# Optimization experiments

Hardware: AMD Instinct MI355X
Metric: run time of the kernel (lower is better)

Reference implementation:

```python
"""Two layers of a conditioned hybrid decoder trunk (causal).

Each layer: macaron half-step SwiGLU FFN -> parallel token mixing (RG-LRU branch,
short gated-conv branch, multi-head latent attention branch, all fed by one combined
input projection, each mapped to D_MODEL, merged by per-channel sigmoid gates, then one
output projection) -> macaron half-step SwiGLU FFN. Every sub-layer is pre-RMSNorm with
adaLN shift/scale/gate from a per-sequence conditioning vector c. One final RMSNorm.

Inputs:  x (BATCH, SEQ, D_MODEL) f32, c (BATCH, D_MODEL) f32, positions (BATCH, SEQ) int32,
         per-layer parameters stacked on a leading DEPTH axis.
Output:  (BATCH, SEQ, D_MODEL).
"""
import jax, jax.numpy as jnp
from jax import lax

D_MODEL = 2048
BATCH = 8
SEQ = 2048
DEPTH = 2

LRU_WIDTH = 1024
LRU_BLOCKS = 8
LRU_BLOCK = LRU_WIDTH // LRU_BLOCKS
LRU_CONV = 4
LRU_C = 8.0
SC_WIDTH = 1024
SC_CONV = 3
N_HEADS = 16
QK_NOPE = 128
QK_ROPE = 64
V_HEAD = 128
KV_RANK = 512
ROPE_THETA = 10000.0
Q_BLOCK = 128
N_BRANCH = 3
D_FF = 5632
N_MOD = 9
EPS = 1e-6
IN_WIDTH = 2 * LRU_WIDTH + 3 * SC_WIDTH + N_HEADS * (QK_NOPE + QK_ROPE) + KV_RANK + QK_ROPE + N_BRANCH * D_MODEL


def _in_sizes():
    return (LRU_WIDTH, LRU_WIDTH, SC_WIDTH, SC_WIDTH, SC_WIDTH,
            N_HEADS * (QK_NOPE + QK_ROPE), KV_RANK, QK_ROPE, N_BRANCH * D_MODEL)


def _split_last(x, sizes):
    idx, acc = [], 0
    for s in sizes[:-1]:
        acc += s
        idx.append(acc)
    return jnp.split(x, idx, axis=-1)


def rmsnorm(x, g):
    xf = x.astype(jnp.float32)
    y = xf * lax.rsqrt(jnp.mean(xf * xf, axis=-1, keepdims=True) + EPS)
    return (y * g.astype(jnp.float32)).astype(x.dtype)


def modulate(h, shift, scale):
    return h * (1 + scale[:, None, :]) + shift[:, None, :]


def causal_depthwise_conv(x, w):
    K, C = w.shape
    return lax.conv_general_dilated(
        x, w[:, None, :].astype(x.dtype), window_strides=(1,), padding=[(K - 1, 0)],
        dimension_numbers=('NWC', 'WIO', 'NWC'), feature_group_count=C)


def swiglu(h, w13, w2):
    g, u = jnp.split(h @ w13, 2, axis=-1)
    return (jax.nn.silu(g) * u) @ w2


def rope_angles(positions):
    half = QK_ROPE // 2
    inv = ROPE_THETA ** (-jnp.arange(half, dtype=jnp.float32) / half)
    ang = positions.astype(jnp.float32)[..., None] * inv
    return jnp.cos(ang), jnp.sin(ang)


def apply_rope(x, cos, sin):
    x1, x2 = jnp.split(x.astype(jnp.float32), 2, axis=-1)
    return jnp.concatenate([x1 * cos - x2 * sin, x2 * cos + x1 * sin], axis=-1).astype(x.dtype)


def rg_lru(x, wa, ba, wx, bx, lam):
    B, S, _ = x.shape
    xb = x.reshape(B, S, LRU_BLOCKS, LRU_BLOCK)
    r = jax.nn.sigmoid(jnp.einsum('bsgi,gij->bsgj', xb, wa).reshape(B, S, LRU_WIDTH) + ba)
    i = jax.nn.sigmoid(jnp.einsum('bsgi,gij->bsgj', xb, wx).reshape(B, S, LRU_WIDTH) + bx)
    log_a = (-LRU_C * jax.nn.softplus(-lam.astype(jnp.float32))) * r.astype(jnp.float32)
    a = jnp.exp(log_a)
    b = jnp.sqrt(-jnp.expm1(2.0 * log_a)) * (i * x).astype(jnp.float32)

    def combine(left, right):
        a1, b1 = left
        a2, b2 = right
        return a1 * a2, a2 * b1 + b2

    _, h = lax.associative_scan(combine, (a, b), axis=1)
    return h.astype(x.dtype)


def mla_attention(q, kv_lat, k_pe, positions, kv_norm_g, w_ukv):
    B, S, _ = q.shape
    q = q.reshape(B, S, N_HEADS, QK_NOPE + QK_ROPE)
    q_nope, q_pe = q[..., :QK_NOPE], q[..., QK_NOPE:]
    cos, sin = rope_angles(positions)
    q_pe = apply_rope(q_pe, cos[:, :, None, :], sin[:, :, None, :])
    k_pe = apply_rope(k_pe, cos, sin)
    kv = (rmsnorm(kv_lat, kv_norm_g) @ w_ukv).reshape(B, S, N_HEADS, QK_NOPE + V_HEAD)
    k_nope, v = kv[..., :QK_NOPE], kv[..., QK_NOPE:]
    scale = (QK_NOPE + QK_ROPE) ** -0.5
    outs = []
    for blk in range(S // Q_BLOCK):
        q0 = blk * Q_BLOCK
        kend = q0 + Q_BLOCK
        s = (jnp.einsum('bqhd,bkhd->bhqk', q_nope[:, q0:kend], k_nope[:, :kend])
             + jnp.einsum('bqhr,bkr->bhqk', q_pe[:, q0:kend], k_pe[:, :kend]))
        s = s.astype(jnp.float32) * scale
        mask = jnp.arange(kend)[None, :] <= (q0 + jnp.arange(Q_BLOCK))[:, None]
        s = jnp.where(mask, s, -jnp.inf)
        p = jax.nn.softmax(s, axis=-1).astype(v.dtype)
        outs.append(jnp.einsum('bhqk,bkhd->bqhd', p, v[:, :kend]))
    return jnp.concatenate(outs, axis=1).reshape(B, S, N_HEADS * V_HEAD)


def hybrid_layer(x, mod, positions, norm_g, ffn_w13, ffn_w2, w_in, lru_conv_w, lru_conv_b,
                 lru_wa, lru_ba, lru_wx, lru_bx, lru_lambda, lru_out, sc_conv_w, sc_out,
                 mla_kv_norm_g, mla_w_ukv, mla_out, w_o):
    sh1, sc1, g1, shm, scm, gm, sh2, sc2, g2 = jnp.split(mod, N_MOD, axis=-1)
    B, S, _ = x.shape

    h = modulate(rmsnorm(x, norm_g[0]), sh1, sc1)
    x = x + 0.5 * g1[:, None, :] * swiglu(h, ffn_w13[0], ffn_w2[0])

    h = modulate(rmsnorm(x, norm_g[1]), shm, scm)
    (lru_x, lru_gate, sc_b, sc_c, sc_x, q, kv_lat, k_pe, gate_logits) = _split_last(h @ w_in, _in_sizes())

    xr = causal_depthwise_conv(lru_x, lru_conv_w) + lru_conv_b
    y_lru = (rg_lru(xr, lru_wa, lru_ba, lru_wx, lru_bx, lru_lambda) * jax.nn.gelu(lru_gate)) @ lru_out

    y_sc = (sc_b * causal_depthwise_conv(sc_c * sc_x, sc_conv_w)) @ sc_out

    y_mla = mla_attention(q, kv_lat, k_pe, positions, mla_kv_norm_g, mla_w_ukv) @ mla_out

    gates = jax.nn.sigmoid(gate_logits.reshape(B, S, N_BRANCH, D_MODEL))
    merged = gates[:, :, 0] * y_lru + gates[:, :, 1] * y_sc + gates[:, :, 2] * y_mla
    x = x + gm[:, None, :] * (merged @ w_o)

    h = modulate(rmsnorm(x, norm_g[2]), sh2, sc2)
    x = x + 0.5 * g2[:, None, :] * swiglu(h, ffn_w13[1], ffn_w2[1])
    return x


def _dense(key, shape, fan_in, gain=1.0):
    return jax.random.normal(key, shape, jnp.float32) * (gain * fan_in ** -0.5)


def setup_inputs(seed: int = 0) -> dict:
    key = jax.random.key(seed)
    ks = jax.random.split(key, 24)
    L = DEPTH
    x = jax.random.normal(ks[0], (BATCH, SEQ, D_MODEL), jnp.float32)
    c = jax.random.normal(ks[1], (BATCH, D_MODEL), jnp.float32)
    positions = jnp.broadcast_to(jnp.arange(SEQ, dtype=jnp.int32)[None, :], (BATCH, SEQ))
    ada_w = _dense(ks[2], (L, D_MODEL, N_MOD * D_MODEL), D_MODEL, 0.5)
    ada_b = 0.02 * jax.random.normal(ks[3], (L, N_MOD * D_MODEL), jnp.float32)
    norm_g = 1.0 + 0.1 * jax.random.normal(ks[4], (L, 3, D_MODEL), jnp.float32)
    ffn_w13 = _dense(ks[5], (L, 2, D_MODEL, 2 * D_FF), D_MODEL)
    ffn_w2 = _dense(ks[6], (L, 2, D_FF, D_MODEL), D_FF)
    w_in = _dense(ks[7], (L, D_MODEL, IN_WIDTH), D_MODEL)
    lru_conv_w = _dense(ks[8], (L, LRU_CONV, LRU_WIDTH), LRU_CONV)
    lru_conv_b = 0.02 * jax.random.normal(ks[9], (L, LRU_WIDTH), jnp.float32)
    lru_wa = _dense(ks[10], (L, LRU_BLOCKS, LRU_BLOCK, LRU_BLOCK), LRU_BLOCK)
    lru_ba = 0.02 * jax.random.normal(ks[11], (L, LRU_WIDTH), jnp.float32)
    lru_wx = _dense(ks[12], (L, LRU_BLOCKS, LRU_BLOCK, LRU_BLOCK), LRU_BLOCK)
    lru_bx = 0.02 * jax.random.normal(ks[13], (L, LRU_WIDTH), jnp.float32)
    u = jax.random.uniform(ks[14], (L, LRU_WIDTH), jnp.float32, 0.9, 0.999)
    a0 = u ** (1.0 / LRU_C)
    lru_lambda = jnp.log(a0) - jnp.log1p(-a0)
    lru_out = _dense(ks[15], (L, LRU_WIDTH, D_MODEL), LRU_WIDTH)
    sc_conv_w = _dense(ks[16], (L, SC_CONV, SC_WIDTH), SC_CONV)
    sc_out = _dense(ks[17], (L, SC_WIDTH, D_MODEL), SC_WIDTH)
    mla_kv_norm_g = 1.0 + 0.1 * jax.random.normal(ks[18], (L, KV_RANK), jnp.float32)
    mla_w_ukv = _dense(ks[19], (L, KV_RANK, N_HEADS * (QK_NOPE + V_HEAD)), KV_RANK)
    mla_out = _dense(ks[20], (L, N_HEADS * V_HEAD, D_MODEL), N_HEADS * V_HEAD)
    w_o = _dense(ks[21], (L, D_MODEL, D_MODEL), D_MODEL)
    final_norm_g = 1.0 + 0.1 * jax.random.normal(ks[22], (D_MODEL,), jnp.float32)
    return {"x": x, "c": c, "positions": positions, "ada_w": ada_w, "ada_b": ada_b,
            "norm_g": norm_g, "ffn_w13": ffn_w13, "ffn_w2": ffn_w2, "w_in": w_in,
            "lru_conv_w": lru_conv_w, "lru_conv_b": lru_conv_b, "lru_wa": lru_wa,
            "lru_ba": lru_ba, "lru_wx": lru_wx, "lru_bx": lru_bx, "lru_lambda": lru_lambda,
            "lru_out": lru_out, "sc_conv_w": sc_conv_w, "sc_out": sc_out,
            "mla_kv_norm_g": mla_kv_norm_g, "mla_w_ukv": mla_w_ukv, "mla_out": mla_out,
            "w_o": w_o, "final_norm_g": final_norm_g}


def reference(x, c, positions, ada_w, ada_b, norm_g, ffn_w13, ffn_w2, w_in, lru_conv_w,
              lru_conv_b, lru_wa, lru_ba, lru_wx, lru_bx, lru_lambda, lru_out, sc_conv_w,
              sc_out, mla_kv_norm_g, mla_w_ukv, mla_out, w_o, final_norm_g):
    c_act = jax.nn.silu(c)
    for l in range(DEPTH):
        mod = c_act @ ada_w[l] + ada_b[l]
        x = hybrid_layer(x, mod, positions, norm_g[l], ffn_w13[l], ffn_w2[l], w_in[l],
                         lru_conv_w[l], lru_conv_b[l], lru_wa[l], lru_ba[l], lru_wx[l],
                         lru_bx[l], lru_lambda[l], lru_out[l], sc_conv_w[l], sc_out[l],
                         mla_kv_norm_g[l], mla_w_ukv[l], mla_out[l], w_o[l])
    return rmsnorm(x, final_norm_g)
```

## Files before the change

### kernel.hip

```cpp
#include <hip/hip_runtime.h>
#include <cstdio>
#include <cstdint>
#define MK_N_LAUNCHES 1
#ifndef G1_BF16
#define G1_BF16 1
#endif
#ifndef GATES_U8
#define GATES_U8 1
#endif
namespace pg8 {
#define PG8_LAS __attribute__((address_space(3)))
typedef unsigned short bf16_t;
typedef short bf16x8 __attribute__((ext_vector_type(8)));
typedef float f32x4 __attribute__((ext_vector_type(4)));
typedef unsigned u32x4 __attribute__((ext_vector_type(4)));
typedef int v4i_t __attribute__((ext_vector_type(4)));
typedef int v8i_t __attribute__((ext_vector_type(8)));
constexpr int BM = 256, BK = 64, HALF = 128, HTB = HALF * BK * 2  , STAGE_BYTES = 8 * HTB, NXCD = 8, WGM = 8;

__host__ __device__ __forceinline__ int lds_byte(int r, int c) { const int st = (r >> 4) * 2 + (c >> 5), rr = r & 15, cc = c & 31, ob = rr * 64 + cc * 2; return st * 1024 + (ob ^ (((ob >> 9) & 1) << 5)); }
__host__ __device__ __forceinline__ void stage_rc(int b, int& R, int& C) { const int st = b / 1024, sb = b % 1024, swz = sb ^ (((sb >> 9) & 1) << 5); R = (st >> 1) * 16 + swz / 64; C = (st & 1) * 32 + (swz % 64) / 2; }
__host__ __device__ __forceinline__ int perm32(int rho) { const int n = rho >> 4, i = rho & 15; return 8 * (i >> 2) + 4 * n + (i & 3); }

template <class E> struct has_mid { static constexpr bool value = false; };
struct Unit { int pm, pn; };
struct Gemm { const bf16_t* A; const bf16_t* Bt; int M, N, K; int ld = 0; };

struct StaticOrder {
    int nM, nN, nwg, G, c;
    __host__ __device__ void init(int M, int N, int G_, int c_) { nM = M / BM; nN = N / BM; nwg = nM * nN; G = G_; c = c_; }
    __host__ __device__ bool next(int i, Unit& u) const {
        const long L = (long)i * G + c; if (L >= nwg) return false;
        int wgid = (int)L; { const int q = nwg / NXCD, r = nwg % NXCD, xcd = wgid % NXCD, off = wgid / NXCD; wgid = (xcd < r ? xcd * (q + 1) : r * (q + 1) + (xcd - r) * q) + off; }
        const int nig = WGM * nN, gid = wgid / nig, fm = gid * WGM, gsz = (nM - fm) < WGM ? (nM - fm) : WGM;
        u.pm = fm + ((wgid % nig) % gsz); u.pn = (wgid % nig) / gsz; return true;
    }
    __device__ __forceinline__ void a_ready(const Unit&) const {}
    __device__ __forceinline__ void done(const Unit&) const {}
};

__device__ __forceinline__ unsigned cvt_pk_bf16(float lo, float hi) { unsigned r; asm volatile("v_cvt_pk_bf16_f32 %0, %1, %2" : "=v"(r) : "v"(lo), "v"(hi)); return r; }
typedef float f32x2 __attribute__((ext_vector_type(2)));
struct PanelOrder {
    int G, c;
    __host__ __device__ void init(int G_, int c_) { G = G_; c = c_; }
    __host__ __device__ bool next(int i, Unit& u) const { const long L = (long)i * G + c; if (L >= 512) return false; const int x = (int)(L & 7), j = (int)(L >> 3); u.pm = 8 * x + (j >> 3); u.pn = j & 7; return true; }
    __device__ __forceinline__ void a_ready(const Unit&) const {}
    __device__ __forceinline__ void done(const Unit&) const {}
};
typedef unsigned u32x2 __attribute__((ext_vector_type(2)));
__device__ __forceinline__ float fast_sigmoid(float x) { return __builtin_amdgcn_rcpf(1.0f + __builtin_amdgcn_exp2f(-1.4426950408889634f * x)); }
__device__ __forceinline__ float gelu_tanh(float x) { return x * fast_sigmoid(1.5957691216057308f * (x + 0.044715f * x * x * x)); }
__device__ __forceinline__ u32x4 pack8_bf16(const f32x4 a, const f32x4 b) { u32x4 w; w.x = cvt_pk_bf16(a[0], a[1]); w.y = cvt_pk_bf16(a[2], a[3]); w.z = cvt_pk_bf16(b[0], b[1]); w.w = cvt_pk_bf16(b[2], b[3]); return w; }
__device__ __forceinline__ void unpack8_bf16(const u32x4 w, f32x4& a, f32x4& b) {
    a[0] = __uint_as_float(w.x << 16); a[1] = __uint_as_float(w.x & 0xffff0000u); a[2] = __uint_as_float(w.y << 16); a[3] = __uint_as_float(w.y & 0xffff0000u);
    b[0] = __uint_as_float(w.z << 16); b[1] = __uint_as_float(w.z & 0xffff0000u); b[2] = __uint_as_float(w.w << 16); b[3] = __uint_as_float(w.w & 0xffff0000u); }

struct EpiNull {
    static constexpr bool PERM = true, AFTER_DRAIN = false; float* sink;
    __device__ __forceinline__ void operator()(f32x4 (&acc)[2][2][4][2], const Unit& u, int wr, int wc, int fr, int fq) const {
        float t = 0.f;
#pragma unroll
        for (int ai = 0; ai < 2; ++ai)
#pragma unroll
            for (int bj = 0; bj < 2; ++bj)
#pragma unroll
                for (int m = 0; m < 4; ++m)
#pragma unroll
                    for (int n = 0; n < 2; ++n) t += acc[ai][bj][m][n][0] + acc[ai][bj][m][n][3];
        if (t == 123456.75f) sink[0] = t; }
};
typedef unsigned long long ssq_t;
typedef int i32x4 __attribute__((ext_vector_type(4)));
__device__ __forceinline__ ssq_t ssq_enc(float t) { return (ssq_t)(t * 16777216.0f); }
__device__ __forceinline__ float ssq_dec(ssq_t v) { return (float)(unsigned)(v >> 32) * 256.0f + (float)(unsigned)v * (1.0f / 16777216.0f); }
__device__ __forceinline__ void ssq_add(ssq_t* p, float t) { atomicAdd(p, ssq_enc(t)); }
constexpr float CB_ENC = 1048576.0f, CB_DEC = 1.0f / 1048576.0f;
__device__ __forceinline__ f32x4 cb_ld4(const int* p) { return __builtin_convertvector(*(const i32x4*)p, f32x4) * CB_DEC; }
__device__ __forceinline__ float sat8(float x) { return __builtin_amdgcn_fmed3f(x, -448.0f, 448.0f); }
__device__ __forceinline__ u32x2 pack8_fp8(const f32x4 a, const f32x4 b) {
    unsigned w0 = 0, w1 = 0; w0 = __builtin_amdgcn_cvt_pk_fp8_f32(sat8(a[0]), sat8(a[1]), w0, false); w0 = __builtin_amdgcn_cvt_pk_fp8_f32(sat8(a[2]), sat8(a[3]), w0, true);
    w1 = __builtin_amdgcn_cvt_pk_fp8_f32(sat8(b[0]), sat8(b[1]), w1, false); w1 = __builtin_amdgcn_cvt_pk_fp8_f32(sat8(b[2]), sat8(b[3]), w1, true); return (u32x2){w0, w1}; }
constexpr float ACT8_SC = 8.0f;
template <bool TILED, bool O8 = false> struct EpiSwiglu {
    static constexpr bool PERM = true, AFTER_DRAIN = false;
    bf16_t* O; int ldc; const ssq_t* ssq; const int* cb; int cbstride; float eps; float dsc;
    __device__ __forceinline__ void operator()(f32x4 (&acc)[2][2][4][2], const Unit& u, int wr, int wc, int fr, int fq) const {
        const int row0 = u.pm * BM + wr * 64 + fr, lc = wc * 32 + 8 * fq, col0 = u.pn * HALF + lc;
        const int* cbp = cb + (size_t)(u.pm >> 3) * cbstride + u.pn * BM + lc;
        f32x4 cv[2][2];
#pragma unroll
        for (int bj = 0; bj < 2; ++bj)
#pragma unroll
            for (int n = 0; n < 2; ++n) cv[bj][n] = cb_ld4(cbp + bj * HALF + 4 * n);
#pragma unroll
        for (int ai = 0; ai < 2; ++ai)
#pragma unroll
            for (int m = 0; m < 4; ++m) { const int row = row0 + ai * HALF + m * 16;
                bf16_t* rowp = TILED ? O + ((size_t)u.pm * (ldc / 64) + 2 * u.pn + (wc >> 1)) * (BM * 64) + (size_t)(row - u.pm * BM) * 64 + (wc & 1) * 32 + 8 * fq
                                    : O + (size_t)row * ldc + col0;
                const float ri = __builtin_amdgcn_rsqf(ssq_dec(ssq[row]) * (1.0f / 2048.0f) + eps) * dsc;
                f32x4 r0, r1;
#pragma unroll
                for (int e = 0; e < 4; ++e) { const float g0 = acc[ai][0][m][0][e] * ri + cv[0][0][e], g1 = acc[ai][0][m][1][e] * ri + cv[0][1][e];
                    r0[e] = g0 * fast_sigmoid(g0) * (acc[ai][1][m][0][e] * ri + cv[1][0][e]); r1[e] = g1 * fast_sigmoid(g1) * (acc[ai][1][m][1][e] * ri + cv[1][1][e]); }
                if constexpr (O8) *(u32x2*)((unsigned char*)O + (size_t)row * ldc + col0) = pack8_fp8(r0 * ACT8_SC, r1 * ACT8_SC);
                else *(u32x4*)rowp = pack8_bf16(r0, r1); }
    }
};
typedef _Float16 f16_t;
__device__ __forceinline__ float h_lo(unsigned w) { return (float)__builtin_bit_cast(_Float16, (unsigned short)(w & 0xffffu)); }
__device__ __forceinline__ float h_hi(unsigned w) { return (float)__builtin_bit_cast(_Float16, (unsigned short)(w >> 16)); }
__device__ __forceinline__ void unpack8_f16(const u32x4 w, f32x4& a, f32x4& b) {
    const unsigned w0 = w[0], w1 = w[1], w2 = w[2], w3 = w[3];
    a[0] = h_lo(w0); a[1] = h_hi(w0); a[2] = h_lo(w1); a[3] = h_hi(w1); b[0] = h_lo(w2); b[1] = h_hi(w2); b[2] = h_lo(w3); b[3] = h_hi(w3); }
__device__ __forceinline__ unsigned pk2_f16(float lo, float hi) {
    const unsigned short l = __builtin_bit_cast(unsigned short, (_Float16)__builtin_fminf(__builtin_fmaxf(lo, -65504.f), 65504.f)), h = __builtin_bit_cast(unsigned short, (_Float16)__builtin_fminf(__builtin_fmaxf(hi, -65504.f), 65504.f));
    return (unsigned)l | ((unsigned)h << 16); }
__device__ __forceinline__ u32x4 pack8_f16(const f32x4 a, const f32x4 b) { u32x4 w; w[0] = pk2_f16(a[0], a[1]); w[1] = pk2_f16(a[2], a[3]); w[2] = pk2_f16(b[0], b[1]); w[3] = pk2_f16(b[2], b[3]); return w; }
template <bool NEXT, bool F8 = false> struct EpiResid {
    static constexpr bool PERM = true, AFTER_DRAIN = false;
    bf16_t* X; const float* gate; bf16_t* An; const float* gn; const float* scn; ssq_t* ssqn; unsigned char* A8; int gstride; float s;
    __device__ __forceinline__ void operator()(f32x4 (&acc)[2][2][4][2], const Unit& u, int wr, int wc, int fr, int fq) const {
        const int row0 = u.pm * BM + wr * 64 + fr, col0 = u.pn * BM + wc * 32 + 8 * fq;
        const unsigned cofs = (unsigned)((u.pm >> 3) * gstride + col0);
        const unsigned e0 = (unsigned)row0 * 2048u + (unsigned)col0;
#pragma unroll
        for (int ah = 0; ah < 4; ++ah) { const int ai = ah >> 1, mb = (ah & 1) * 2; u32x4 xw[2][2];
#pragma unroll
            for (int mm = 0; mm < 2; ++mm)
#pragma unroll
                for (int bj = 0; bj < 2; ++bj) xw[mm][bj] = *(const u32x4*)(X + (size_t)(e0 + (unsigned)(ai * HALF + (mb + mm) * 16) * 2048u + bj * HALF));
            float ss[2] = {0.f, 0.f};
#pragma unroll
            for (int bj = 0; bj < 2; ++bj) { f32x4 gv[2], nv[2];
#pragma unroll
                for (int n = 0; n < 2; ++n) { gv[n] = *(const f32x4*)(gate + (size_t)(cofs + bj * HALF + 4 * n)) * s;
                    if (NEXT) nv[n] = *(const f32x4*)(gn + (size_t)(unsigned)(col0 + bj * HALF + 4 * n)) * (*(const f32x4*)(scn + (size_t)(cofs + bj * HALF + 4 * n)) + 1.0f); }
#pragma unroll
                for (int mm = 0; mm < 2; ++mm) { const int m = mb + mm; const unsigned off = e0 + (unsigned)(ai * HALF + m * 16) * 2048u + bj * HALF;
                    f32x4 a, b; unpack8_f16(xw[mm][bj], a, b); a += gv[0] * acc[ai][bj][m][0]; b += gv[1] * acc[ai][bj][m][1];
                    *(u32x4*)(X + (size_t)off) = pack8_f16(a, b);
                    if (NEXT) { ss[mm] += ((a[0] * a[0] + a[1] * a[1]) + (a[2] * a[2] + a[3] * a[3])) + ((b[0] * b[0] + b[1] * b[1]) + (b[2] * b[2] + b[3] * b[3]));
                        const f32x4 an = a * nv[0], bn = b * nv[1]; *(u32x4*)(An + (size_t)off) = pack8_bf16(an, bn);
                        if (F8) *(u32x2*)(A8 + (size_t)off) = pack8_fp8(an, bn); } } }
            if (NEXT) {
#pragma unroll
                for (int mm = 0; mm < 2; ++mm) { float t = ss[mm]; t += __shfl_xor(t, 16); t += __shfl_xor(t, 32); if (fq == 0) ssq_add(ssqn + row0 + ai * HALF + (mb + mm) * 16, t); } }
            asm volatile("" ::: "memory"); }
    }
};
template <int MODE, bool QF8> struct EpiWin {
    static constexpr bool PERM = true, AFTER_DRAIN = false;
    bf16_t *LRUX, *LRUG, *SCB, *SCC, *SCX, *Q, *KVLAT, *GATES, *KPE; ssq_t* ssq; const ssq_t* ssqn; const int* cb; int cbstride; float eps;
    __device__ __forceinline__ void operator()(f32x4 (&acc)[2][2][4][2], const Unit& u, int wr, int wc, int fr, int fq) const {
        const int t = u.pn; bf16_t* base; int pitch, cbs, act = 0;
        if (MODE == 0) { const int tq = QF8 ? 20 : 32;
            if (t < 4) { base = LRUX; pitch = 1024; cbs = 256 * t; }
            else if (t < 8) { base = LRUG; pitch = 1024; cbs = 256 * (t - 4); act = 1; }
            else if (t < 12) { base = SCB; pitch = 1024; cbs = 256 * (t - 8); }
            else if (t < 16) { base = SCC; pitch = 1024; cbs = 256 * (t - 12); }
            else if (t < 20) { base = SCX; pitch = 1024; cbs = 256 * (t - 16); }
            else if (t < tq) { base = Q; pitch = 3072; cbs = 256 * (t - 20); }
            else if (t < tq + 2) { base = KVLAT; pitch = 512; cbs = 256 * (t - tq); act = 3; }
            else if (!G1_BF16 || t == tq + 2) { base = KPE; pitch = 64; cbs = 0; act = 4; }
            else { base = GATES; pitch = 6144; cbs = 2048 + 256 * (t - (tq + 3)); act = 2; }
        } else if (MODE == 2) {
            if (t < 4) { base = LRUX; pitch = 1024; cbs = 256 * t; }
            else if (t < 8) { base = LRUG; pitch = 1024; cbs = 256 * (t - 4); act = 1; }
            else if (t < 12) { base = SCB; pitch = 1024; cbs = 256 * (t - 8); }
            else if (t < 16) { base = SCC; pitch = 1024; cbs = 256 * (t - 12); }
            else if (t < 20) { base = SCX; pitch = 1024; cbs = 256 * (t - 16); }
            else if (t < 32) { base = Q; pitch = 3072; cbs = 256 * (t - 20); }
            else if (t < 34) { base = KVLAT; pitch = 512; cbs = 256 * (t - 32); act = 3; }
            else if (t < 58) { base = GATES; pitch = 6144; cbs = 256 * (t - 34); act = 2; }
            else { base = KPE; pitch = 64; cbs = 0; act = 4; }
        } else { const int tg = QF8 ? 12 : 0;
            if (t < tg) { base = Q; pitch = 3072; cbs = 256 * t; }
            else { base = GATES; pitch = 6144; cbs = 256 * (t - tg) + ((G1_BF16 && t >= tg + 8) ? 2048 : 0); act = 2; }
        }
        const float dsc = MODE >= 1 ? (1.0f / 64.0f) : 1.0f;
        const int row0 = u.pm * BM + wr * 64 + fr;
        bf16_t* p0 = base + (size_t)row0 * pitch + cbs + wc * 32 + 8 * fq;
        const size_t rstep = (size_t)16 * pitch;
        const int* cbp = cb + (size_t)(u.pm >> 3) * cbstride + (MODE == 1 ? (QF8 ? (G1_BF16 ? 7936 : 5888) : 8960) : 0) + u.pn * BM + wc * 32 + 8 * fq;
        if (act == 4) {
            if (wc < 2) { f32x4 cv[1][2]; cv[0][0] = cb_ld4(cbp); cv[0][1] = cb_ld4(cbp + 4);
#pragma unroll
                for (int ai = 0; ai < 2; ++ai)
#pragma unroll
                    for (int m = 0; m < 4; ++m) { const float ri = __builtin_amdgcn_rsqf(ssq_dec(ssqn[row0 + ai * HALF + m * 16]) * (1.0f / 2048.0f) + eps) * dsc;
                        *(u32x4*)(p0 + (size_t)(ai * 8 + m) * rstep) = pack8_bf16(acc[ai][0][m][0] * ri + cv[0][0], acc[ai][0][m][1] * ri + cv[0][1]); }
            }
            return;
        }
        f32x4 cv[2][2];
#pragma unroll
        for (int bj = 0; bj < 2; ++bj)
#pragma unroll
            for (int n = 0; n < 2; ++n) cv[bj][n] = cb_ld4(cbp + bj * HALF + 4 * n);
#pragma unroll
        for (int ai = 0; ai < 2; ++ai)
#pragma unroll
            for (int m = 0; m < 4; ++m) { bf16_t* rowp = p0 + (size_t)(ai * 8 + m) * rstep;
                const float ri = __builtin_amdgcn_rsqf(ssq_dec(ssqn[row0 + ai * HALF + m * 16]) * (1.0f / 2048.0f) + eps) * dsc;
                f32x4 v[2][2];
#pragma unroll
                for (int bj = 0; bj < 2; ++bj)
#pragma unroll
                    for (int n = 0; n < 2; ++n) v[bj][n] = acc[ai][bj][m][n] * ri + cv[bj][n];
                if (act == 1) {
#pragma unroll
                    for (int bj = 0; bj < 2; ++bj)
#pragma unroll
                        for (int n = 0; n < 2; ++n)
#pragma unroll
                            for (int e = 0; e < 4; ++e) v[bj][n][e] = gelu_tanh(v[bj][n][e]);
                } else if (act == 2) {
#pragma unroll
                    for (int bj = 0; bj < 2; ++bj)
#pragma unroll
                        for (int n = 0; n < 2; ++n)
#pragma unroll
                            for (int e = 0; e < 4; ++e) v[bj][n][e] = fast_sigmoid(v[bj][n][e]);
                } else if (act == 3) { float s = 0.f;
#pragma unroll
                    for (int bj = 0; bj < 2; ++bj)
#pragma unroll
                        for (int n = 0; n < 2; ++n) { const f32x4 x = v[bj][n]; s += (x[0] * x[0] + x[1] * x[1]) + (x[2] * x[2] + x[3] * x[3]); }
                    s += __shfl_xor(s, 16); s += __shfl_xor(s, 32);
                    if (fq == 0) ssq_add(ssq + row0 + ai * HALF + m * 16, s); }
                if (GATES_U8 && act == 2) { unsigned char* r8 = (unsigned char*)base + (size_t)(row0 + ai * HALF + m * 16) * pitch + cbs + wc * 32 + 8 * fq;
#pragma unroll
                    for (int bj = 0; bj < 2; ++bj) { unsigned w0 = 0u, w1 = 0u;
#pragma unroll
                        for (int e = 0; e < 4; ++e) { w0 = __builtin_amdgcn_cvt_pk_u8_f32(v[bj][0][e] * 255.0f, e, w0); w1 = __builtin_amdgcn_cvt_pk_u8_f32(v[bj][1][e] * 255.0f, e, w1); }
                        *(u32x2*)(r8 + bj * HALF) = (u32x2){w0, w1}; } }
                else { *(u32x4*)rowp = pack8_bf16(v[0][0], v[0][1]); *(u32x4*)(rowp + HALF) = pack8_bf16(v[1][0], v[1][1]); }
                asm volatile("" ::: "memory"); }
    }
};
struct EpiKV {
    static constexpr bool PERM = true, AFTER_DRAIN = false;
    bf16_t *KN, *V; const ssq_t* ssq; float eps;
    __device__ __forceinline__ void operator()(f32x4 (&acc)[2][2][4][2], const Unit& u, int wr, int wc, int fr, int fq) const {
        const int row0 = u.pm * BM + wr * 64 + fr, col0 = u.pn * HALF + wc * 32 + 8 * fq;
#pragma unroll
        for (int ai = 0; ai < 2; ++ai)
#pragma unroll
            for (int m = 0; m < 4; ++m) { const int row = row0 + ai * HALF + m * 16; const float ri = __builtin_amdgcn_rsqf(ssq_dec(ssq[row]) * (1.0f / 512.0f) + eps);
                *(u32x4*)(KN + (size_t)row * 2048 + col0) = pack8_bf16(acc[ai][0][m][0] * ri, acc[ai][0][m][1] * ri);
                *(u32x4*)(V + (size_t)row * 2048 + col0) = pack8_bf16(acc[ai][1][m][0] * ri, acc[ai][1][m][1] * ri); }
    }
};
struct EpiMerge3 {
    static constexpr bool PERM = true, AFTER_DRAIN = false;
    bf16_t* Mg; const unsigned char* G; int gp;
    static __device__ __forceinline__ void un8(const u32x2 w, f32x4& a, f32x4& b) {
        a[0] = __builtin_fmaxf((float)(w[0] & 0xffu), 0.00390625f); a[1] = __builtin_fmaxf((float)((w[0] >> 8) & 0xffu), 0.00390625f); a[2] = __builtin_fmaxf((float)((w[0] >> 16) & 0xffu), 0.00390625f); a[3] = __builtin_fmaxf((float)(w[0] >> 24), 0.00390625f);
        b[0] = __builtin_fmaxf((float)(w[1] & 0xffu), 0.00390625f); b[1] = __builtin_fmaxf((float)((w[1] >> 8) & 0xffu), 0.00390625f); b[2] = __builtin_fmaxf((float)((w[1] >> 16) & 0xffu), 0.00390625f); b[3] = __builtin_fmaxf((float)(w[1] >> 24), 0.00390625f); }
    static __device__ __forceinline__ f32x4 rcp4(f32x4 g) { f32x4 r; r[0] = __builtin_amdgcn_rcpf(g[0]); r[1] = __builtin_amdgcn_rcpf(g[1]); r[2] = __builtin_amdgcn_rcpf(g[2]); r[3] = __builtin_amdgcn_rcpf(g[3]); return r; }
    __device__ __forceinline__ bool mid_at(int t) const { return t == 16 || t == 32; }
    __device__ __forceinline__ void mid(f32x4 (&acc)[2][2][4][2], const Unit& u, int wr, int wc, int fr, int fq, int t) const {
        const int row0 = u.pm * BM + wr * 64 + fr, col0 = u.pn * BM + wc * 32 + 8 * fq + (t == 16 ? 0 : 2048);
        const unsigned char* g0p = G + (size_t)row0 * gp + col0;
#pragma unroll
        for (int ai = 0; ai < 2; ++ai) { u32x2 nw[4][2], dw[4][2];
#pragma unroll
            for (int m = 0; m < 4; ++m)
#pragma unroll
                for (int bj = 0; bj < 2; ++bj) { const size_t ro = (size_t)(ai * HALF + m * 16);
                    nw[m][bj] = *(const u32x2*)(g0p + ro * gp + bj * HALF); dw[m][bj] = *(const u32x2*)(g0p + ro * gp + bj * HALF + 2048); }
#pragma unroll
            for (int m = 0; m < 4; ++m)
#pragma unroll
                for (int bj = 0; bj < 2; ++bj) { f32x4 n0, n1, d0, d1; un8(nw[m][bj], n0, n1); un8(dw[m][bj], d0, d1);
                    acc[ai][bj][m][0] *= n0 * rcp4(d0); acc[ai][bj][m][1] *= n1 * rcp4(d1); }
            asm volatile("" ::: "memory"); }
    }
    __device__ __forceinline__ void operator()(f32x4 (&acc)[2][2][4][2], const Unit& u, int wr, int wc, int fr, int fq) const {
        const int row0 = u.pm * BM + wr * 64 + fr, col0 = u.pn * BM + wc * 32 + 8 * fq;
        const unsigned char* g0p = G + (size_t)row0 * gp + col0 + 4096; bf16_t* m0p = Mg + (size_t)row0 * 2048 + col0;
#pragma unroll
        for (int ai = 0; ai < 2; ++ai) { u32x2 gw[4][2];
#pragma unroll
            for (int m = 0; m < 4; ++m)
#pragma unroll
                for (int bj = 0; bj < 2; ++bj) gw[m][bj] = *(const u32x2*)(g0p + (size_t)(ai * HALF + m * 16) * gp + bj * HALF);
#pragma unroll
            for (int m = 0; m < 4; ++m)
#pragma unroll
                for (int bj = 0; bj < 2; ++bj) { f32x4 g0, g1; un8(gw[m][bj], g0, g1);
                    *(u32x4*)(m0p + (size_t)(ai * HALF + m * 16) * 2048 + bj * HALF) = pack8_bf16(acc[ai][bj][m][0] * (g0 * (1.0f / 255.0f)), acc[ai][bj][m][1] * (g1 * (1.0f / 255.0f))); }
            asm volatile("" ::: "memory"); }
    }
};
template <> struct has_mid<EpiMerge3> { static constexpr bool value = true; };
template <bool FIRST> struct EpiMerge {
    static constexpr bool PERM = true, AFTER_DRAIN = false;
    bf16_t* Mg; const bf16_t* G; int gp;
    __device__ __forceinline__ void operator()(f32x4 (&acc)[2][2][4][2], const Unit& u, int wr, int wc, int fr, int fq) const {
        const int row0 = u.pm * BM + wr * 64 + fr, col0 = u.pn * BM + wc * 32 + 8 * fq;
        const bf16_t* g0p = G + (size_t)row0 * gp + col0; bf16_t* m0p = Mg + (size_t)row0 * 2048 + col0;
#pragma unroll
        for (int ai = 0; ai < 2; ++ai) { u32x4 gw[4][2], mw[4][2];
#pragma unroll
            for (int m = 0; m < 4; ++m)
#pragma unroll
                for (int bj = 0; bj < 2; ++bj) { const size_t ro = (size_t)(ai * HALF + m * 16);
                    gw[m][bj] = *(const u32x4*)(g0p + ro * gp + bj * HALF); if (!FIRST) mw[m][bj] = *(const u32x4*)(m0p + ro * 2048 + bj * HALF); }
#pragma unroll
            for (int m = 0; m < 4; ++m)
#pragma unroll
                for (int bj = 0; bj < 2; ++bj) { const size_t ro = (size_t)(ai * HALF + m * 16);
                    f32x4 g0, g1; unpack8_bf16(gw[m][bj], g0, g1); f32x4 v0 = acc[ai][bj][m][0] * g0, v1 = acc[ai][bj][m][1] * g1;
                    if (!FIRST) { f32x4 m0, m1; unpack8_bf16(mw[m][bj], m0, m1); v0 += m0; v1 += m1; }
                    *(u32x4*)(m0p + ro * 2048 + bj * HALF) = pack8_bf16(v0, v1); }
            asm volatile("" ::: "memory"); }
    }
};
template <bool F> struct FragA_ { bf16x8 v[4][2]; }; template <> struct FragA_<true> { v8i_t v[4]; };
template <bool F> struct FragB_ { bf16x8 v[2][2]; }; template <> struct FragB_<true> { v8i_t v[2]; };
template <class Epi, class Sched, bool ALIGN_EPI = false, bool SP2 = false, bool REVK = false, bool ATILED = false, bool BTILED = false, bool FP8 = false>
__device__ __forceinline__ void gemm_phase(PG8_LAS unsigned char* lds, const Gemm g, const Sched S, const Epi E, int wave_id) {
    unsigned m1_ = ~0u; asm volatile("" : "+s"(m1_)); int tid_ = wave_id * 64 + (int)__builtin_amdgcn_mbcnt_hi(m1_, __builtin_amdgcn_mbcnt_lo(m1_, 0u)); asm volatile("" : "+v"(tid_));
    const int tid = tid_, wid = __builtin_amdgcn_readfirstlane(tid >> 6), lane = tid & 63, wr = wid >> 2, wc = wid & 3, fr = lane & 15, fq = lane >> 4;
    const int K = g.K, nt = K / BK, LD = g.ld ? g.ld : K;
    unsigned voffA[2], voffB[2];
#pragma unroll
    for (int i = 0; i < 2; ++i) { int R, C; stage_rc(tid * 16 + i * 8192, R, C); const int Rb = Epi::PERM ? ((R & ~31) + perm32(R & 31)) : R;
        voffA[i] = ATILED ? (unsigned)(R * BK + C) * 2u : (unsigned)(R * LD + C) * 2u; voffB[i] = BTILED ? (unsigned)(Rb * BK + C) * 2u : (unsigned)(Rb * LD + C) * 2u; }
    const size_t kstep = REVK ? (size_t)0 - (size_t)(BK * 2) : (size_t)(BK * 2), kbase = REVK ? (size_t)(K - BK) * 2 : (size_t)0;
    const size_t hstep = (size_t)HALF * LD * 2;
    const size_t kstepB = BTILED ? (size_t)(BM * BK * 2) : kstep, hstepB = BTILED ? (size_t)(HALF * BK * 2) : hstep;
    const size_t kstepA = ATILED ? (size_t)(BM * BK * 2) : kstep, hstepA = ATILED ? (size_t)(HALF * BK * 2) : hstep;
    const size_t tstep = 2 * hstep;
    const unsigned ldsw = (unsigned)wid * 1024u;
    const int aoff = lds_byte(wr * 64 + fr, fq * 8), boff = lds_byte(wc * 32 + fr, fq * 8);
#define PG8_SA(b, h) (((b) * 2 + (h)) * HTB)
#define PG8_SB(b, h) ((4 + (b) * 2 + (h)) * HTB)
#define PG8_STAGE(bufoff, gbase, voff) do { _Pragma("unroll") for (int _i = 0; _i < 2; ++_i) \
        __builtin_amdgcn_global_load_lds((const unsigned*)((const char*)(gbase) + (voff)[_i]), (PG8_LAS unsigned*)(lds + (bufoff) + ldsw + _i * 8192), 16, 0, 0); } while (0)
#define PG8_LDA(dst, b, h) do { if constexpr (FP8) { _Pragma("unroll") for (int m = 0; m < 4; ++m) { const v4i_t lo_ = *(const PG8_LAS v4i_t*)(lds + PG8_SA(b, h) + aoff + m * 2048), hi_ = *(const PG8_LAS v4i_t*)(lds + PG8_SA(b, h) + aoff + m * 2048 + 1024); dst.v[m] = __builtin_shufflevector(lo_, hi_, 0, 1, 2, 3, 4, 5, 6, 7); } } \
        else { _Pragma("unroll") for (int m = 0; m < 4; ++m) _Pragma("unroll") for (int k = 0; k < 2; ++k) dst.v[m][k] = *(const PG8_LAS bf16x8*)(lds + PG8_SA(b, h) + aoff + m * 2048 + k * 1024); } } while (0)
#define PG8_LDB(dst, b, h) do { if constexpr (FP8) { _Pragma("unroll") for (int n = 0; n < 2; ++n) { const v4i_t lo_ = *(const PG8_LAS v4i_t*)(lds + PG8_SB(b, h) + boff + n * 2048), hi_ = *(const PG8_LAS v4i_t*)(lds + PG8_SB(b, h) + boff + n * 2048 + 1024); dst.v[n] = __builtin_shufflevector(lo_, hi_, 0, 1, 2, 3, 4, 5, 6, 7); } } \
        else { _Pragma("unroll") for (int n = 0; n < 2; ++n) _Pragma("unroll") for (int k = 0; k < 2; ++k) dst.v[n][k] = *(const PG8_LAS bf16x8*)(lds + PG8_SB(b, h) + boff + n * 2048 + k * 1024); } } while (0)
#define PG8_MMA(ai, bj, At, Bt) do { __builtin_amdgcn_s_setprio(1); \
        if constexpr (FP8) { _Pragma("unroll") for (int m = 0; m < 4; ++m) _Pragma("unroll") for (int n = 0; n < 2; ++n) \
            asm volatile("v_mfma_scale_f32_16x16x128_f8f6f4 %0, %1, %2, %0, %3, %3 op_sel_hi:[0,0,0]" : "+v"(acc[ai][bj][m][n]) : "v"(Bt.v[n]), "v"(At.v[m]), "v"(sc_one)); } \
        else { _Pragma("unroll") for (int m = 0; m < 4; ++m) _Pragma("unroll") for (int n = 0; n < 2; ++n) _Pragma("unroll") for (int k = 0; k < 2; ++k) \
            acc[ai][bj][m][n] = __builtin_amdgcn_mfma_f32_16x16x32_bf16(Bt.v[n][k], At.v[m][k], acc[ai][bj][m][n], 0, 0, 0); } \
        __builtin_amdgcn_s_setprio(0); } while (0)
#define PG8_WAIT_V(n) asm volatile("s_waitcnt vmcnt(" #n ")" ::: "memory")
#define PG8_WAIT_L(n) asm volatile("s_waitcnt lgkmcnt(" #n ")" ::: "memory")
#define PG8_BAR __builtin_amdgcn_s_barrier()
#define PG8_SCHED __builtin_amdgcn_sched_barrier(0)
    Unit cur, nxt; int ui = 0;
    if (!S.next(0, cur)) return;
    f32x4 acc[2][2][4][2];
#pragma unroll
    for (int a = 0; a < 2; ++a)
#pragma unroll
        for (int b = 0; b < 2; ++b)
#pragma unroll
            for (int m = 0; m < 4; ++m)
#pragma unroll
                for (int n = 0; n < 2; ++n) acc[a][b][m][n] = (f32x4){0.f, 0.f, 0.f, 0.f};
    int sc_one = 0x7f7f7f7f; asm volatile("" : "+v"(sc_one));
    FragA_<FP8> At; FragB_<FP8> B0, B1;
    const char* cA = (const char*)g.A + (size_t)cur.pm * tstep + kbase; const char* cB = (const char*)g.Bt + (size_t)cur.pn * tstep + kbase;
    S.a_ready(cur);
    if constexpr (SP2) {
        PG8_STAGE(PG8_SB(0, 0), cB, voffB); PG8_STAGE(PG8_SB(0, 1), cB + hstepB, voffB); PG8_STAGE(PG8_SA(0, 0), cA, voffA); PG8_STAGE(PG8_SA(0, 1), cA + hstepA, voffA);
        if (wr == 1) PG8_BAR;
        PG8_WAIT_V(2); PG8_BAR;
        PG8_STAGE(PG8_SB(1, 0), cB + kstepB, voffB); PG8_STAGE(PG8_SA(1, 0), cA + kstepA, voffA); PG8_STAGE(PG8_SB(1, 1), cB + hstepB + kstepB, voffB);
        PG8_WAIT_V(6); PG8_BAR;
    } else {
        PG8_STAGE(PG8_SB(0, 0), cB, voffB); PG8_STAGE(PG8_SA(0, 0), cA, voffA); PG8_STAGE(PG8_SB(0, 1), cB + hstepB, voffB); PG8_STAGE(PG8_SA(0, 1), cA + hstepA, voffA);
        if (wr == 1) PG8_BAR;
        PG8_WAIT_V(4); PG8_BAR;
        PG8_STAGE(PG8_SB(1, 0), cB + kstepB, voffB); PG8_STAGE(PG8_SA(1, 0), cA + kstepA, voffA); PG8_STAGE(PG8_SB(1, 1), cB + hstepB + kstepB, voffB);
        PG8_WAIT_V(6); PG8_BAR;
    }
    for (;;) {
        const bool has_next = S.next(ui + 1, nxt);
        const char* nA = has_next ? (const char*)g.A + (size_t)nxt.pm * tstep + kbase : cA; const char* nB = has_next ? (const char*)g.Bt + (size_t)nxt.pn * tstep + kbase : cB;
        for (int t = 0; t < nt; t += 2) {
            if constexpr (has_mid<Epi>::value) { if (E.mid_at(t)) { int fr_m = fr, fq_m = fq; asm volatile("" : "+v"(fr_m), "+v"(fq_m)); E.mid(acc, cur, wr, wc, fr_m, fq_m, t); } }
            const bool last = (t == nt - 2);
            const char* a1 = cA + (size_t)(t + 1) * kstepA;
            const char* a2 = last ? nA : cA + (size_t)(t + 2) * kstepA; const char* b2 = last ? nB : cB + (size_t)(t + 2) * kstepB;
            const char* a3 = a2 + kstepA; const char* b3 = b2 + kstepB;
            if (last && has_next) S.a_ready(nxt);
            if constexpr (SP2) {
            PG8_LDB(B0, 0, 0); PG8_LDB(B1, 0, 1); PG8_SCHED; PG8_LDA(At, 0, 0); PG8_STAGE(PG8_SA(1, 1), a1 + hstepA, voffA);
            PG8_WAIT_V(8); PG8_WAIT_L(0); PG8_BAR; PG8_MMA(0, 0, At, B0); PG8_MMA(0, 1, At, B1); PG8_BAR; PG8_SCHED;
            PG8_LDA(At, 0, 1); PG8_STAGE(PG8_SB(0, 0), b2, voffB); PG8_STAGE(PG8_SB(0, 1), b2 + hstepB, voffB); PG8_STAGE(PG8_SA(0, 0), a2, voffA);
            PG8_WAIT_V(8); PG8_WAIT_L(0); PG8_BAR; PG8_MMA(1, 0, At, B0); PG8_MMA(1, 1, At, B1); PG8_BAR; PG8_SCHED;
            PG8_LDB(B0, 1, 0); PG8_LDB(B1, 1, 1); PG8_SCHED; PG8_LDA(At, 1, 0); PG8_STAGE(PG8_SA(0, 1), a2 + hstepA, voffA);
            PG8_WAIT_V(8); PG8_WAIT_L(0); PG8_BAR; PG8_MMA(0, 0, At, B0); PG8_MMA(0, 1, At, B1); PG8_BAR; PG8_SCHED;
            PG8_LDA(At, 1, 1); PG8_STAGE(PG8_SB(1, 0), b3, voffB); PG8_STAGE(PG8_SB(1, 1), b3 + hstepB, voffB); PG8_STAGE(PG8_SA(1, 0), a3, voffA);
            PG8_WAIT_V(8); PG8_WAIT_L(0); PG8_BAR; PG8_MMA(1, 0, At, B0); PG8_MMA(1, 1, At, B1); PG8_BAR; PG8_SCHED;
            } else {
            PG8_LDB(B0, 0, 0); PG8_SCHED; PG8_LDA(At, 0, 0); PG8_STAGE(PG8_SA(1, 1), a1 + hstepA, voffA);
            PG8_WAIT_L(8); PG8_BAR; PG8_WAIT_L(0); PG8_MMA(0, 0, At, B0); PG8_BAR; PG8_SCHED;
            PG8_LDB(B1, 0, 1); PG8_STAGE(PG8_SB(0, 0), b2, voffB);
            PG8_BAR; PG8_WAIT_L(0); PG8_MMA(0, 1, At, B1); PG8_BAR;
            PG8_LDA(At, 0, 1); PG8_STAGE(PG8_SA(0, 0), a2, voffA);
            PG8_BAR; PG8_WAIT_L(0); PG8_MMA(1, 0, At, B0); PG8_BAR; PG8_SCHED;
            PG8_STAGE(PG8_SB(0, 1), b2 + hstepB, voffB);
            PG8_WAIT_V(6); PG8_BAR; PG8_MMA(1, 1, At, B1); PG8_BAR;
            PG8_LDB(B0, 1, 0); PG8_SCHED; PG8_LDA(At, 1, 0); PG8_STAGE(PG8_SA(0, 1), a2 + hstepA, voffA);
            PG8_WAIT_L(8); PG8_BAR; PG8_WAIT_L(0); PG8_MMA(0, 0, At, B0); PG8_BAR; PG8_SCHED;
            PG8_LDB(B1, 1, 1); PG8_STAGE(PG8_SB(1, 0), b3, voffB);
            PG8_BAR; PG8_WAIT_L(0); PG8_MMA(0, 1, At, B1); PG8_BAR;
            PG8_LDA(At, 1, 1); PG8_STAGE(PG8_SA(1, 0), a3, voffA);
            PG8_BAR; PG8_WAIT_L(0); PG8_MMA(1, 0, At, B0); PG8_BAR; PG8_SCHED;
            PG8_STAGE(PG8_SB(1, 1), b3 + hstepB, voffB);
            PG8_WAIT_V(6); PG8_BAR; PG8_MMA(1, 1, At, B1); PG8_BAR;
            }
        }
        if constexpr (FP8) { asm volatile("s_nop 15\n\ts_nop 15\n\ts_nop 15\n\ts_nop 15\n\ts_nop 15" ::: "memory"); }
        if constexpr (ALIGN_EPI) { if (wr == 0) PG8_BAR; }
        if constexpr (!Epi::AFTER_DRAIN) { int fr_e = fr, fq_e = fq; asm volatile("" : "+v"(fr_e), "+v"(fq_e));
            E(acc, cur, wr, wc, fr_e, fq_e); S.done(cur); }
        if (!has_next) break;
#pragma unroll
        for (int a = 0; a < 2; ++a)
#pragma unroll
            for (int b = 0; b < 2; ++b)
#pragma unroll
                for (int m = 0; m < 4; ++m)
#pragma unroll
                    for (int n = 0; n < 2; ++n) acc[a][b][m][n] = (f32x4){0.f, 0.f, 0.f, 0.f};
        cur = nxt; cA = nA; cB = nB; ++ui;
        if constexpr (ALIGN_EPI) { if (wr == 1) PG8_BAR; }
    }
    PG8_WAIT_V(0);
    if constexpr (!ALIGN_EPI) { if (wr == 0) PG8_BAR; }
    PG8_BAR;
    if constexpr (Epi::AFTER_DRAIN) { E.fused(acc, cur, wr, wc, fr, fq, lds, wid, lane); S.done(cur); }
#undef PG8_SA
#undef PG8_SB
#undef PG8_STAGE
#undef PG8_LDA
#undef PG8_LDB
#undef PG8_MMA
#undef PG8_WAIT_V
#undef PG8_WAIT_L
#undef PG8_BAR
#undef PG8_SCHED
}
}
namespace att {
#define ATT_LAS __attribute__((address_space(3)))
typedef unsigned short bf16;
typedef short bf16x8 __attribute__((ext_vector_type(8)));
typedef short s16x4 __attribute__((ext_vector_type(4)));
typedef float f32x16 __attribute__((ext_vector_type(16)));
typedef float f32x4 __attribute__((ext_vector_type(4)));
typedef unsigned u32x4 __attribute__((ext_vector_type(4)));
constexpr int NW = 8, QBLK = 32, KVBLK = 64, QB = NW * QBLK;
constexpr int SEQ = 2048, NH = 16, QPITCH = 3072, KPITCH = 2048, PEPITCH = 64, OPITCH = 4096  , QHEAD = 192;
constexpr float SCALE = 0.07216878364870322f;
constexpr float THR = 8.f;
constexpr int SHM_V = 16384, SHM_KN = 16384, SHM_KP = 8192;
constexpr int OFF_V = 0, OFF_KN = 3 * SHM_V, OFF_KP = OFF_KN + 2 * SHM_KN, OFF_WS = OFF_KP + 2 * SHM_KP, LDS_BYTES = OFF_WS + NW * 64 * 4;
#define ATT_KSWZ(row, colB) ((row) * 256 + ((colB) ^ (((row) & 7) << 4)))
#define ATT_KPSWZ(row, ch) ((row) * 128 + ((((ch) ^ (((row) >> 1) & 7))) << 4))
#define ATT_SBAR() __builtin_amdgcn_sched_barrier(0)
__device__ __forceinline__ int v_st(int k, int c) { const int kk = (k & ~0xC) | ((k & 4) << 1) | ((k & 8) >> 1); return ((kk >> 3) * 4 + (c >> 5)) * 512 + ((kk & 7) * 32 + (c & 31)) * 2; }
__device__ __forceinline__ int v_rd_base(int lane) { return ((lane & 3) << 3) | (((lane >> 2) & 3) << 6) | (((lane >> 4) & 1) << 5) | (((lane >> 5) & 1) << 8); }
constexpr int v_rd_off(int d0, int ks, int half) { return d0 * 512 + ks * 4096 + half * 2048; }
__device__ __forceinline__ int crow(int r, int hi) { return (r & 3) + 8 * (r >> 2) + 4 * hi; }
__device__ __forceinline__ unsigned cvtpk(float lo, float hi) { unsigned r; asm volatile("v_cvt_pk_bf16_f32 %0, %1, %2" : "=v"(r) : "v"(lo), "v"(hi)); return r; }
__device__ __forceinline__ void mask_tile(f32x16& p0, f32x16& p1, int dq) {
    const float NEG = -__builtin_inff();
#pragma unroll
    for (int r = 0; r < 16; ++r) { const int c = (r & 3) + 8 * (r >> 2); if (dq - c < 0) p0[r] = NEG; if (dq - c - 32 < 0) p1[r] = NEG; }
}
__device__ __forceinline__ void partialSM(f32x16& p0, f32x16& p1, float& m_reg, float& mn, float& alpha) {
    float pmax = p0[0];
#pragma unroll
    for (int r = 1; r < 16; ++r) pmax = fmaxf(pmax, p0[r]);
#pragma unroll
    for (int r = 0; r < 16; ++r) pmax = fmaxf(pmax, p1[r]);
    { auto rr = __builtin_amdgcn_permlane32_swap(__float_as_uint(pmax), __float_as_uint(pmax), false, false); pmax = fmaxf(__uint_as_float(rr[0]), __uint_as_float(rr[1])); }
    constexpr float C2 = 1.4426950408889634f * SCALE;
    if (__builtin_expect(__all((pmax - m_reg) * SCALE <= THR), 1)) { mn = m_reg; alpha = 1.f; }
    else { mn = fmaxf(m_reg, pmax); alpha = __builtin_amdgcn_exp2f((m_reg - mn) * C2); m_reg = mn; }
    const float mnL = -mn * C2;
#pragma unroll
    for (int r = 0; r < 16; ++r) p0[r] = fmaf(p0[r], C2, mnL);
#pragma unroll
    for (int r = 0; r < 16; ++r) p1[r] = fmaf(p1[r], C2, mnL);
#pragma unroll
    for (int r = 0; r < 16; ++r) p0[r] = __builtin_amdgcn_exp2f(p0[r]);
}
__device__ __forceinline__ void finishSM(f32x16& p0, f32x16& p1, float alpha, float& l_reg, bf16x8& pa0, bf16x8& pa1, bf16x8& pa2, bf16x8& pa3) {
#pragma unroll
    for (int r = 0; r < 16; ++r) p1[r] = __builtin_amdgcn_exp2f(p1[r]);
    float ps = 0;
#pragma unroll
    for (int r = 0; r < 16; ++r) ps += p0[r];
#pragma unroll
    for (int r = 0; r < 16; ++r) ps += p1[r];
    { auto rr = __builtin_amdgcn_permlane32_swap(__float_as_uint(ps), __float_as_uint(ps), false, false); ps = __uint_as_float(rr[0]) + __uint_as_float(rr[1]); }
    l_reg = l_reg * alpha + ps;
#define ATT_PK4(P, B_, OUT) do { unsigned a0 = cvtpk(P[B_+0], P[B_+1]), a1 = cvtpk(P[B_+2], P[B_+3]);                          \
        unsigned b0 = cvtpk(P[B_+4], P[B_+5]), b1 = cvtpk(P[B_+6], P[B_+7]);                                             \
        auto r0 = __builtin_amdgcn_permlane32_swap(a0, b0, false, false); auto r1 = __builtin_amdgcn_permlane32_swap(a1, b1, false, false); \
        u32x4 w = {r0[0], r1[0], r0[1], r1[1]}; OUT = __builtin_bit_cast(bf16x8, w); } while (0)
    ATT_PK4(p0, 0, pa0); ATT_PK4(p0, 8, pa1); ATT_PK4(p1, 0, pa2); ATT_PK4(p1, 8, pa3);
#undef ATT_PK4
}
__device__ __forceinline__ void qkt(f32x16& p0, f32x16& p1, ATT_LAS const char* lds, int kbuf, int r32, int hi, const bf16x8* qr) {
    p0 = f32x16{}; p1 = f32x16{};
    ATT_LAS const char* kb[4];
#pragma unroll
    for (int dd = 0; dd < 4; ++dd) kb[dd] = lds + OFF_KN + kbuf * SHM_KN + ATT_KSWZ(r32, (dd * 16 + hi * 8) * 2);
#pragma unroll
    for (int d0 = 0; d0 < 8; ++d0) { ATT_LAS const char* a = kb[d0 & 3] + (d0 >> 2) * 128;
        const bf16x8 b0 = *(ATT_LAS const bf16x8*)a;
        const bf16x8 b1 = *(ATT_LAS const bf16x8*)(a + 32 * 256);
        p0 = __builtin_amdgcn_mfma_f32_32x32x16_bf16(b0, qr[d0], p0, 0, 0, 0);
        p1 = __builtin_amdgcn_mfma_f32_32x32x16_bf16(b1, qr[d0], p1, 0, 0, 0); }
#pragma unroll
    for (int d1 = 0; d1 < 4; ++d1) { ATT_LAS const char* a = lds + OFF_KP + kbuf * SHM_KP + ATT_KPSWZ(r32, 2 * d1 + hi);
        const bf16x8 b0 = *(ATT_LAS const bf16x8*)a;
        const bf16x8 b1 = *(ATT_LAS const bf16x8*)(a + 32 * 128);
        p0 = __builtin_amdgcn_mfma_f32_32x32x16_bf16(b0, qr[8 + d1], p0, 0, 0, 0);
        p1 = __builtin_amdgcn_mfma_f32_32x32x16_bf16(b1, qr[8 + d1], p1, 0, 0, 0); }
}
__device__ __forceinline__ void pv_tile(f32x16* o, int vb0, bf16x8 pa0, bf16x8 pa1, bf16x8 pa2, bf16x8 pa3) {
#define ATT_TRRD(dst, off) asm volatile("ds_read_b64_tr_b16 %0, %1 offset:%2" : "=&v"(dst) : "v"(vb0), "i"(off) : "memory")
#define ATT_PV_RD(S, d0) do { constexpr int b_ = OFF_V + v_rd_off(d0, 0, 0); \
        ATT_TRRD(S##l0, b_); ATT_TRRD(S##h0, b_ + 2048); ATT_TRRD(S##l1, b_ + 4096); ATT_TRRD(S##h1, b_ + 6144); ATT_TRRD(S##l2, b_ + 8192); ATT_TRRD(S##h2, b_ + 10240); ATT_TRRD(S##l3, b_ + 12288); ATT_TRRD(S##h3, b_ + 14336); } while (0)
#define ATT_PV_MM(S, d0) do { \
        o[d0] = __builtin_amdgcn_mfma_f32_32x32x16_bf16(pa0, (bf16x8){S##l0[0], S##l0[1], S##l0[2], S##l0[3], S##h0[0], S##h0[1], S##h0[2], S##h0[3]}, o[d0], 0, 0, 0);   \
        o[d0] = __builtin_amdgcn_mfma_f32_32x32x16_bf16(pa1, (bf16x8){S##l1[0], S##l1[1], S##l1[2], S##l1[3], S##h1[0], S##h1[1], S##h1[2], S##h1[3]}, o[d0], 0, 0, 0);   \
        o[d0] = __builtin_amdgcn_mfma_f32_32x32x16_bf16(pa2, (bf16x8){S##l2[0], S##l2[1], S##l2[2], S##l2[3], S##h2[0], S##h2[1], S##h2[2], S##h2[3]}, o[d0], 0, 0, 0);   \
        o[d0] = __builtin_amdgcn_mfma_f32_32x32x16_bf16(pa3, (bf16x8){S##l3[0], S##l3[1], S##l3[2], S##l3[3], S##h3[0], S##h3[1], S##h3[2], S##h3[3]}, o[d0], 0, 0, 0); } while (0)
#define ATT_LGK(n) do { asm volatile("s_waitcnt lgkmcnt(" #n ")" ::: "memory"); ATT_SBAR(); } while (0)
    s16x4 Al0, Al1, Al2, Al3, Ah0, Ah1, Ah2, Ah3, Bl0, Bl1, Bl2, Bl3, Bh0, Bh1, Bh2, Bh3;
    ATT_PV_RD(A, 0);
    ATT_PV_RD(B, 1); ATT_LGK(8); ATT_PV_MM(A, 0); ATT_SBAR();
    ATT_PV_RD(A, 2); ATT_LGK(8); ATT_PV_MM(B, 1); ATT_SBAR();
    ATT_PV_RD(B, 3); ATT_LGK(8); ATT_PV_MM(A, 2); ATT_SBAR();
    ATT_LGK(0); ATT_PV_MM(B, 3);
#undef ATT_LGK
#undef ATT_PV_MM
#undef ATT_PV_RD
#undef ATT_TRRD
}
__device__ __forceinline__ void attn_unit(int b, int h, int qb, const bf16* __restrict__ Q, const bf16* __restrict__ KN, const bf16* __restrict__ KPE, const bf16* __restrict__ V, bf16* __restrict__ O, ATT_LAS char* lds, int wave_id) {
    unsigned m1_ = ~0u; asm volatile("" : "+s"(m1_)); int tid_ = wave_id * 64 + (int)__builtin_amdgcn_mbcnt_hi(m1_, __builtin_amdgcn_mbcnt_lo(m1_, 0u)); asm volatile("" : "+v"(tid_));
    const int tid = tid_, wid = __builtin_amdgcn_readfirstlane(tid >> 6), lane = tid & 63, r32 = lane & 31, hi = lane >> 5;
    const size_t rowbase = (size_t)b * SEQ; const int q0 = qb * QB, NT = (q0 + QB) / KVBLK;
    const int qlo = q0 + wid * QBLK, qm = qlo + r32 - 4 * hi;
    ATT_LAS float* ws = (ATT_LAS float*)(lds + OFF_WS) + wid * 64; ATT_LAS float* li_l = ws; ATT_LAS float* al_l = ws + 32;
    const int sr = tid >> 4, sc = (tid & 15) * 8, vst0 = v_st(sr, sc), vst1 = v_st(32 + sr, sc), kws = ATT_KSWZ(sr, sc * 2);
    const int pr = tid >> 3, pc = tid & 7, kpw = ATT_KPSWZ(pr, pc);
    const bf16* gK = KN + (rowbase + sr) * KPITCH + h * 128 + sc;
    const bf16* gV = V + (rowbase + sr) * KPITCH + h * 128 + sc;
    const bf16* gP = KPE + (rowbase + pr) * PEPITCH + pc * 8;
    const int vb0 = (int)(uintptr_t)lds + v_rd_base(lane);
    bf16x8 st_k0, st_k1, st_v0, st_v1, st_p;
#define ATT_SLOAD(t) do { const size_t ko_ = (size_t)(t) * KVBLK; st_v0 = *(const bf16x8*)(gV + ko_ * KPITCH); st_v1 = *(const bf16x8*)(gV + (ko_ + 32) * KPITCH); \
        st_k0 = *(const bf16x8*)(gK + ko_ * KPITCH); st_k1 = *(const bf16x8*)(gK + (ko_ + 32) * KPITCH); st_p = *(const bf16x8*)(gP + ko_ * PEPITCH); } while (0)
#define ATT_SWRITE(kbf, vbf) do { *(ATT_LAS bf16x8*)(lds + OFF_V + (vbf) * SHM_V + vst0) = st_v0; *(ATT_LAS bf16x8*)(lds + OFF_V + (vbf) * SHM_V + vst1) = st_v1; \
        *(ATT_LAS bf16x8*)(lds + OFF_KN + (kbf) * SHM_KN + kws) = st_k0; *(ATT_LAS bf16x8*)(lds + OFF_KN + (kbf) * SHM_KN + kws + 32 * 256) = st_k1; \
        *(ATT_LAS bf16x8*)(lds + OFF_KP + (kbf) * SHM_KP + kpw) = st_p; } while (0)
#define ATT_VMW() asm volatile("s_waitcnt vmcnt(0)" ::: "memory")
    bf16x8 qr[12];
    { const bf16* Qw = Q + (rowbase + qlo + r32) * QPITCH + h * QHEAD + hi * 8;
#pragma unroll
      for (int d0 = 0; d0 < 12; ++d0) qr[d0] = *(const bf16x8*)(Qw + d0 * 16); }
    ATT_SLOAD(0); ATT_VMW(); ATT_SWRITE(0, 0); __syncthreads();
    float m_reg = -1e30f, l_reg = 0.f; f32x16 o[4] = {};
#define ATT_RESC(a) do { if (__any((a) < 1.f)) { if (hi == 0) al_l[r32] = (a); asm volatile("s_waitcnt lgkmcnt(0)" ::: "memory");              \
        _Pragma("unroll") for (int d_ = 0; d_ < 4; ++d_) _Pragma("unroll") for (int r = 0; r < 16; ++r) o[d_][r] *= al_l[crow(r, hi)]; } } while (0)
    const bool grpB = wid >= 4;
    bf16x8 pa0 = {}, pa1 = {}, pa2 = {}, pa3 = {};
    bool act_prev = false; int kbuf = 0, vbuf = 0, vprev = 0;
    for (int t = 0; t < NT; ++t) {
        const int vnext = (vbuf == 2) ? 0 : vbuf + 1;
        if (t + 1 < NT) ATT_SLOAD(t + 1);
        ATT_SBAR();
        const int kb_ = t * KVBLK; const bool act = kb_ <= qlo + QBLK - 1;
        if (grpB && act_prev) { pv_tile(o, vb0 + vprev * SHM_V, pa0, pa1, pa2, pa3); ATT_SBAR(); }
        if (act) {
            f32x16 p0, p1; qkt(p0, p1, lds, kbuf, r32, hi, qr);
            if (kb_ + KVBLK - 1 > qlo) mask_tile(p0, p1, qm - kb_);
            float mn, alpha; partialSM(p0, p1, m_reg, mn, alpha);
            ATT_RESC(alpha);
            finishSM(p0, p1, alpha, l_reg, pa0, pa1, pa2, pa3); ATT_SBAR();
            if (!grpB) pv_tile(o, vb0 + vbuf * SHM_V, pa0, pa1, pa2, pa3); }
        ATT_SBAR();
        if (t + 1 < NT) { ATT_VMW(); ATT_SWRITE(kbuf ^ 1, vnext); }
        __syncthreads();
        act_prev = act; vprev = vbuf; vbuf = vnext; kbuf ^= 1;
    }
    if (grpB && act_prev) pv_tile(o, vb0 + vprev * SHM_V, pa0, pa1, pa2, pa3);
    if (hi == 0) li_l[r32] = l_reg; asm volatile("s_waitcnt lgkmcnt(0)" ::: "memory");
    float rli[16];
#pragma unroll
    for (int r = 0; r < 16; ++r) rli[r] = __builtin_amdgcn_rcpf(li_l[crow(r, hi)]);
    bf16* Ow = O + (rowbase + qlo) * OPITCH + h * 128;
#pragma unroll
    for (int r = 0; r < 16; ++r) { const int orow = crow(r, hi);
#pragma unroll
        for (int d0 = 0; d0 < 4; ++d0) { const float v = o[d0][r] * rli[r]; const float vn = __shfl_xor(v, 1);
            if ((r32 & 1) == 0) *(unsigned*)(Ow + (size_t)orow * OPITCH + d0 * 32 + r32) = cvtpk(v, vn); } }
    __syncthreads();
#undef ATT_SLOAD
#undef ATT_SWRITE
#undef ATT_VMW
#undef ATT_RESC
}
}
#ifndef MK_N_LAUNCHES
#define MK_N_LAUNCHES 1
#endif
constexpr int NWAVES = 8;
constexpr int NB = 8, SEQ = 2048, M = NB * SEQ, D = 2048, DFF = 5632, LW = 1024, NHD = 16, KVR = 512, INW = 14912, INWP = 15104, MODW = 9 * 2048, NL = 2;
constexpr float EPS = 1e-6f;
constexpr int PPL = 9, N_PHASES = 3 + PPL * NL;
constexpr int CBW = 15104;
constexpr size_t MiB = 1u << 20;
constexpr size_t WS_CTL = 0, CTL_ZERO_BYTES = 4 * MiB;
constexpr size_t WS_SSQ = 12 * MiB + 768 * 1024;
constexpr size_t WS_SSQN = 12 * MiB;
constexpr size_t WS_CB = 1 * MiB;
constexpr size_t WS_MOD = 4 * MiB;
constexpr size_t WS_COS = 6 * MiB, WS_SIN = 8 * MiB;
constexpr size_t WS_AGG = 10 * MiB;
constexpr size_t WS_WAX = 11 * MiB;
constexpr size_t WS_W = 16 * MiB, W_LAYER = 219 * MiB;
#ifndef FP8_Q
#define FP8_Q 1
#endif
#ifndef FP8_ALL
#define FP8_ALL 0
#endif
#ifndef FP8_DN
#define FP8_DN 15
#endif
constexpr bool fp8_dn(int l, int f) { return ((FP8_DN >> (2 * l + f)) & 1) != 0; }
#ifndef FP8_G4
#define FP8_G4 0
#endif
#ifndef G1_BF16
#define G1_BF16 1
#endif
constexpr int WIN_QF8 = FP8_Q, WINB_REAL = FP8_ALL ? 0 : (WIN_QF8 ? 5696 : 8768), WINB_PADEND = FP8_ALL ? 0 : (WIN_QF8 ? 5888 : 8960), WINB_ROWS = G1_BF16 ? 7936 : WINB_PADEND, WINF_ROWS = FP8_ALL ? 15104 : (WIN_QF8 ? (G1_BF16 ? 7168 : 9216) : 6144);
static_assert(!G1_BF16 || (FP8_Q && !FP8_ALL), "G1_BF16 needs the q + gates fp8 split");
constexpr size_t WO_WIN8 = FP8_ALL ? 132 * MiB : 168 * MiB;
constexpr size_t WO_W13 = 0, WO_W2 = 88 * MiB, WO_WIN = 132 * MiB, WO_WCAT = 191 * MiB  , WO_LRUO = WO_WCAT, WO_SCO = WO_WCAT + 1024 * 2, WO_MLAO = WO_WCAT + 2048 * 2, WO_UKV = 207 * MiB, WO_WO = 211 * MiB;
constexpr int YP = 4096;
constexpr size_t WS_HN = 456 * MiB;
constexpr size_t WS_LRUX = 520 * MiB, WS_LRUG = 552 * MiB, WS_SCB = 584 * MiB, WS_SCC = 616 * MiB, WS_SCX = 648 * MiB, WS_Q = 680 * MiB, WS_KVLAT = 776 * MiB, WS_GATES = 792 * MiB, WS_KPE = 984 * MiB;
constexpr size_t WS_ACT = 520 * MiB;
constexpr size_t WS_KN = 986 * MiB, WS_V = 1050 * MiB;
constexpr size_t WS_R = 456 * MiB, WS_GX = 488 * MiB;
constexpr size_t WS_YCAT = 1114 * MiB, WS_YLRU = WS_YCAT, WS_YSC = WS_YCAT + 1024 * 2, WS_ATT = WS_YCAT + 2048 * 2;
constexpr size_t WS_MERGED = 520 * MiB;
constexpr size_t WS_XH = 1242 * MiB;
constexpr size_t WS_A8 = 1306 * MiB;
constexpr size_t WS_END = 1338 * MiB;
static_assert(WS_W + NL * W_LAYER <= WS_HN && WS_ACT + (size_t)M * DFF * 2 <= WS_KN && WS_KPE + (size_t)M * 64 * 2 <= WS_KN && WS_YCAT + (size_t)M * YP * 2 <= WS_XH && WS_GX + (size_t)M * LW * 2 <= WS_LRUX && WS_XH + (size_t)M * D * 2 <= WS_A8 && WS_A8 + (size_t)M * D <= WS_END, "d_ws map");
static_assert(WS_SSQN + (size_t)NL * 3 * M * 8 <= WS_SSQ && WS_SSQ + (size_t)NL * M * 8 <= WS_W && WS_WAX + (size_t)NL * 2 * 8 * 16384 * 2 <= WS_SSQN && WS_CB + (size_t)NL * 3 * NB * CBW * 4 <= CTL_ZERO_BYTES && WS_MOD + (size_t)NL * NB * MODW * 4 <= WS_COS, "zeroed region map");
constexpr int CW_TMO = 0, CW_CODE = 1, CW_BAR = 4096;
constexpr int RING_OFF = 0, RING_BYTES = 131072;
constexpr int LDSCTL_OFF = RING_BYTES, MISC_OFF = LDSCTL_OFF + 320;
constexpr int LDS_BYTES = 147456;
#define GAS __attribute__((address_space(1)))
#define LAS __attribute__((address_space(3)))
typedef unsigned short bf16;
typedef unsigned v4u __attribute__((ext_vector_type(4)));
typedef unsigned v2u __attribute__((ext_vector_type(2)));
typedef float f32x4 __attribute__((ext_vector_type(4)));
typedef short bf16x8 __attribute__((ext_vector_type(8)));
typedef GAS unsigned gu32;
#define RLX_AGENT __ATOMIC_RELAXED, __HIP_MEMORY_SCOPE_AGENT
#define LDS_WAIT() asm volatile("s_waitcnt lgkmcnt(0)" ::: "memory")
#define VM_WAIT() asm volatile("s_waitcnt vmcnt(0)" ::: "memory")
__device__ __forceinline__ unsigned f2bf(float f) { unsigned u = __builtin_bit_cast(unsigned, f); return (u + 0x7fffu + ((u >> 16) & 1u)) >> 16; }
__device__ __forceinline__ unsigned pk2(float lo, float hi) { return f2bf(lo) | (f2bf(hi) << 16); }
__device__ __forceinline__ float bf2f(unsigned short b) { return __uint_as_float((unsigned)b << 16); }
__device__ __forceinline__ void unpack8(const v4u w, float (&f)[8]) {
    f[0] = __uint_as_float(w.x << 16); f[1] = __uint_as_float(w.x & 0xffff0000u); f[2] = __uint_as_float(w.y << 16); f[3] = __uint_as_float(w.y & 0xffff0000u);
    f[4] = __uint_as_float(w.z << 16); f[5] = __uint_as_float(w.z & 0xffff0000u); f[6] = __uint_as_float(w.w << 16); f[7] = __uint_as_float(w.w & 0xffff0000u); }
__device__ __forceinline__ v4u pack8(const float (&f)[8]) { v4u w; w.x = pk2(f[0], f[1]); w.y = pk2(f[2], f[3]); w.z = pk2(f[4], f[5]); w.w = pk2(f[6], f[7]); return w; }

#define XB_TMO      128
#define XB_XCNT(j)  (256  + 64 * (j))
#define XB_XSUB(j)  (1280 + 64 * (j))
#define XB_XGEN(j)  (2304 + 64 * (j))
#define XB_TOP      3328
#define XB_TOPGEN   3392
#define XCD_BAR_WORDS 3456
#define XB_SPIN_CAP (1u << 18)

__device__ __forceinline__ unsigned xb_ld(unsigned* p)              { return __hip_atomic_load(p, __ATOMIC_RELAXED, __HIP_MEMORY_SCOPE_AGENT); }
__device__ __forceinline__ unsigned xb_add(unsigned* p, unsigned v) { return __hip_atomic_fetch_add(p, v, __ATOMIC_RELAXED, __HIP_MEMORY_SCOPE_AGENT); }
__device__ __forceinline__ unsigned xb_xcc_id() { return (unsigned)__builtin_amdgcn_s_getreg((3 << 11) | 20) & 0xFu; }
#define XB_SPIN(cond, bar) do { unsigned _sp = 0; while (cond) { __builtin_amdgcn_s_sleep(1); \
    if ((++_sp & 255u) == 0u) { if (xb_ld(&(bar)[XB_TMO])) break; if (_sp > XB_SPIN_CAP) { atomicAdd(&(bar)[XB_TMO], 1u); break; } } } } while (0)

struct XcdBarrier {
    unsigned* bar; unsigned x;
    volatile LAS unsigned* st;
};

__device__ __forceinline__ XcdBarrier xcd_barrier_post(unsigned* bar, volatile LAS unsigned* st) {
    XcdBarrier b; b.bar = bar; b.x = xb_xcc_id(); b.st = st;
    if (threadIdx.x == 0) (void)xb_add(&bar[XB_XCNT(b.x)], 1u);
    return b;
}
__device__ __forceinline__ void xcd_barrier_complete(unsigned* bar, unsigned x, unsigned& nloc, unsigned& nx) {
    const unsigned G = gridDim.x * gridDim.y * gridDim.z;
    unsigned sum, cnt, mine, sp = 0u;
    for (;;) {
        sum = 0u; cnt = 0u; mine = 0u;
#pragma unroll
        for (unsigned j = 0; j < 16; ++j) { const unsigned c = xb_ld(&bar[XB_XCNT(j)]); sum += c; cnt += (c > 0u) ? 1u : 0u; mine = (j == x) ? c : mine; }
        if (sum == G) break;
        __builtin_amdgcn_s_sleep(1);
        if ((++sp & 255u) == 0u) { if (xb_ld(&bar[XB_TMO])) break; if (sp > XB_SPIN_CAP) { atomicAdd(&bar[XB_TMO], 1u); break; } }
    }
    nloc = mine > 0u ? mine : 1u; nx = cnt > 0u ? cnt : 1u;
}

__device__ __forceinline__ void xcd_barrier(const XcdBarrier& b) {
    asm volatile("s_waitcnt vmcnt(0)" ::: "memory");
    __syncthreads();
    if (threadIdx.x == 0) {
        unsigned* bar = b.bar;
        __builtin_amdgcn_s_waitcnt(0);
        unsigned nloc = b.st[0], nx = b.st[1];
        if (nloc == 0u) { xcd_barrier_complete(bar, b.x, nloc, nx); b.st[0] = nloc; b.st[1] = nx; }
        const unsigned old = xb_add(&bar[XB_XSUB(b.x)], 1u);
        const unsigned gen = old / nloc;
        if (old + 1u == (gen + 1u) * nloc) {
            __builtin_amdgcn_fence(__ATOMIC_RELEASE, "agent");
            asm volatile("s_waitcnt vmcnt(0)" ::: "memory");
            const unsigned og = xb_add(&bar[XB_TOP], 1u);
            const unsigned tg = og / nx;
            if (og + 1u == (tg + 1u) * nx) xb_add(&bar[XB_TOPGEN], 1u);
            else XB_SPIN(xb_ld(&bar[XB_TOPGEN]) == tg, bar);
            __builtin_amdgcn_fence(__ATOMIC_ACQUIRE, "agent");
            xb_add(&bar[XB_XGEN(b.x)], 1u);
            asm volatile("s_waitcnt vmcnt(0)" ::: "memory");
        } else {
            XB_SPIN(xb_ld(&bar[XB_XGEN(b.x)]) == gen, bar);
            __builtin_amdgcn_fence(__ATOMIC_ACQUIRE, "agent");
            asm volatile("s_waitcnt vmcnt(0)" ::: "memory");
        }
    }
    __syncthreads();
}
struct Frame {
    LAS unsigned char* lds; volatile LAS unsigned* MISC; gu32* ctl;
    int tid, lane, wave, vcu, G;
    GAS float* out; GAS unsigned char* ws;
};
typedef __attribute__((address_space(4))) const char* kaddr_t;
__device__ __forceinline__ const float* in_ptr(int i) { kaddr_t ka = (kaddr_t)__builtin_amdgcn_kernarg_segment_ptr(); asm volatile("" : "+s"(ka)); typedef GAS const float* cfp_t; typedef __attribute__((address_space(4))) const cfp_t* kpp_t; return (const float*)(*(kpp_t)(ka + 8 * i)); }
__device__ __forceinline__ GAS unsigned char* karg_ptr(int i) { kaddr_t ka = (kaddr_t)__builtin_amdgcn_kernarg_segment_ptr(); asm volatile("" : "+s"(ka)); typedef GAS unsigned char* gp_t; typedef __attribute__((address_space(4))) const gp_t* kpp_t; return *(kpp_t)(ka + 8 * i); }
enum { I_X = 0, I_C = 1, I_POS = 2, I_ADAW = 3, I_ADAB = 4, I_NORMG = 5, I_W13 = 6, I_W2 = 7, I_WIN = 8, I_LCW = 9, I_LCB = 10, I_LWA = 11, I_LBA = 12, I_LWX = 13, I_LBX = 14, I_LAM = 15,
       I_LOUT = 16, I_SCW = 17, I_SCOUT = 18, I_KVG = 19, I_UKV = 20, I_MLAO = 21, I_WO = 22, I_FING = 23 };
__device__ __forceinline__ float wave_sum(float v) {
#pragma unroll
    for (int o = 1; o < 64; o <<= 1) v += __shfl_xor(v, o);
    return v;
}
template <bool CB, bool F8 = false>
__device__ __forceinline__ void transpose_item(const float* W, int K, int N, bf16* WT, int dst_row0, int k0, int n0, const float* ks, LAS float* scr, int lane, const float* shp, float (&cbacc)[8], bool tiled = false, int ldk = 0) {
    float v[32];
    const GAS float* wp = (const GAS float*)W + (size_t)(k0 + (lane >> 5)) * N + n0 + (lane & 31);
#pragma unroll
    for (int i = 0; i < 32; ++i) { v[i] = *wp; wp += 2 * (size_t)N; asm volatile("" : "+v"(wp)); }
    if (CB) {
        LAS float* sht = scr + 64 * 33;
        float sv[8];
#pragma unroll
        for (int b = 0; b < 8; ++b) sv[b] = ((const GAS float*)shp)[(size_t)b * MODW + k0 + lane];
#pragma unroll
        for (int b = 0; b < 8; ++b) sht[(b * 2 + (lane & 1)) * 32 + (lane >> 1)] = sv[b];
        LDS_WAIT(); asm volatile("" ::: "memory");
#pragma unroll
        for (int b = 0; b < 8; ++b) { float a = 0.f;
#pragma unroll
            for (int i = 0; i < 32; ++i) a += sht[(b * 2 + (lane >> 5)) * 32 + i] * v[i];
            cbacc[b] += a; asm volatile("" ::: "memory"); }
    }
    if (ks) {
#pragma unroll
        for (int i = 0; i < 32; ++i) v[i] *= ks[k0 + 2 * i + (lane >> 5)]; }
#pragma unroll
    for (int i = 0; i < 32; ++i) scr[(2 * i + (lane >> 5)) * 33 + (lane & 31)] = v[i];
    LDS_WAIT(); asm volatile("" ::: "memory");
    const int c = lane & 7;
#pragma unroll
    for (int j = 0; j < 4; ++j) { const int n = (lane >> 3) + 8 * j; const LAS float* s = scr + (8 * c) * 33 + n;
        v4u o; o.x = pk2(s[0 * 33], s[1 * 33]); o.y = pk2(s[2 * 33], s[3 * 33]); o.z = pk2(s[4 * 33], s[5 * 33]); o.w = pk2(s[6 * 33], s[7 * 33]);
        const int rr = dst_row0 + n;
        if constexpr (F8) { unsigned w0 = 0, w1 = 0;
            w0 = __builtin_amdgcn_cvt_pk_fp8_f32(pg8::sat8(s[0 * 33] * 64.f), pg8::sat8(s[1 * 33] * 64.f), w0, false); w0 = __builtin_amdgcn_cvt_pk_fp8_f32(pg8::sat8(s[2 * 33] * 64.f), pg8::sat8(s[3 * 33] * 64.f), w0, true);
            w1 = __builtin_amdgcn_cvt_pk_fp8_f32(pg8::sat8(s[4 * 33] * 64.f), pg8::sat8(s[5 * 33] * 64.f), w1, false); w1 = __builtin_amdgcn_cvt_pk_fp8_f32(pg8::sat8(s[6 * 33] * 64.f), pg8::sat8(s[7 * 33] * 64.f), w1, true);
            *(GAS v2u*)((GAS unsigned char*)WT + (size_t)rr * (ldk ? ldk : K) + k0 + 8 * c) = (v2u){w0, w1}; } else {
        const size_t eo = tiled ? ((size_t)(rr >> 8) * (K >> 6) + (k0 >> 6)) * 16384 + (size_t)(rr & 255) * 64 + 8 * c : (size_t)rr * (ldk ? ldk : K) + k0 + 8 * c;
        *(GAS v4u*)(WT + eo) = o; } }
    LDS_WAIT(); asm volatile("" ::: "memory");
}
typedef float p0_f32x16 __attribute__((ext_vector_type(16)));
template <bool F8>
__device__ __forceinline__ void transpose_item_cb(const float* W, int K, int N, bf16* WT, int dst_row0, int k0, int n0, LAS unsigned* scr, int lane, const float* shp, p0_f32x16& acc) {
    const int h = lane >> 5, n = lane & 31;
    float v[32];
    const GAS float* wp = (const GAS float*)W + (size_t)(k0 + 32 * h) * N + n0 + n;
#pragma unroll
    for (int i = 0; i < 32; ++i) { v[i] = *wp; wp += (size_t)N; asm volatile("" : "+v"(wp)); }
    const GAS float* sp = (const GAS float*)shp + (size_t)(n & 7) * MODW + k0 + 32 * h;
    f32x4 sa[8];
#pragma unroll
    for (int j = 0; j < 8; ++j) sa[j] = *(const GAS f32x4*)(sp + 4 * j);
    const float msk = n < 8 ? 1.0f : 0.0f;
    unsigned w[16];
#pragma unroll
    for (int t = 0; t < 16; ++t) w[t] = pg8::cvt_pk_bf16(v[2 * t], v[2 * t + 1]);
#pragma unroll
    for (int j = 0; j < 4; ++j) { const f32x4 s0 = sa[2 * j] * msk, s1 = sa[2 * j + 1] * msk;
        v4u a; a.x = pg8::cvt_pk_bf16(s0[0], s0[1]); a.y = pg8::cvt_pk_bf16(s0[2], s0[3]); a.z = pg8::cvt_pk_bf16(s1[0], s1[1]); a.w = pg8::cvt_pk_bf16(s1[2], s1[3]);
        v4u b; b.x = w[4 * j]; b.y = w[4 * j + 1]; b.z = w[4 * j + 2]; b.w = w[4 * j + 3];
        acc = __builtin_amdgcn_mfma_f32_32x32x16_bf16(__builtin_bit_cast(bf16x8, a), __builtin_bit_cast(bf16x8, b), acc, 0, 0, 0); }
    if constexpr (F8) {
#pragma unroll
        for (int t = 0; t < 8; ++t) { unsigned x = 0; x = __builtin_amdgcn_cvt_pk_fp8_f32(pg8::sat8(v[4 * t] * 64.f), pg8::sat8(v[4 * t + 1] * 64.f), x, false); x = __builtin_amdgcn_cvt_pk_fp8_f32(pg8::sat8(v[4 * t + 2] * 64.f), pg8::sat8(v[4 * t + 3] * 64.f), x, true);
            scr[(8 * h + t) * 33 + n] = x; }
        LDS_WAIT(); asm volatile("" ::: "memory");
        const int c = lane & 3;
#pragma unroll
        for (int jj = 0; jj < 2; ++jj) { const int nn = (lane >> 2) + 16 * jj; const LAS unsigned* s = scr + (4 * c) * 33 + nn;
            v4u o; o.x = s[0]; o.y = s[33]; o.z = s[66]; o.w = s[99];
            *(GAS v4u*)((GAS unsigned char*)WT + (size_t)(dst_row0 + nn) * K + k0 + 16 * c) = o; }
    } else {
#pragma unroll
        for (int t = 0; t < 16; ++t) scr[(16 * h + t) * 33 + n] = w[t];
        LDS_WAIT(); asm volatile("" ::: "memory");
        const int c = lane & 7;
#pragma unroll
        for (int jj = 0; jj < 4; ++jj) { const int nn = (lane >> 3) + 8 * jj; const LAS unsigned* s = scr + (4 * c) * 33 + nn;
            v4u o; o.x = s[0]; o.y = s[33]; o.z = s[66]; o.w = s[99];
            *(GAS v4u*)(WT + (size_t)(dst_row0 + nn) * K + k0 + 8 * c) = o; }
    }
    LDS_WAIT(); asm volatile("" ::: "memory");
}
#ifndef W2_TILED
#define W2_TILED false
#endif
constexpr int TI_W13 = (D / 64) * (2 * DFF / 32), TI_W2 = (DFF / 64) * (D / 32), TI_WIN = (D / 64) * (INW / 32), TI_LRUO = (LW / 64) * (D / 32), TI_UKV = (KVR / 64) * (4096 / 32), TI_DD = (D / 64) * (D / 32), TI_WAX = 8 * 2 * 4;
constexpr int TH_W13 = TI_W13 / 4, TH_WIN = TI_WIN / 4, TH_LAYER = 2 * TH_W13 + TH_WIN;
constexpr int TL_LAYER = 2 * TI_W2 + 2 * TI_LRUO + TI_UKV + 2 * TI_DD + 2 * TI_WAX, TU_LAYER = TH_LAYER + TL_LAYER;
__device__ __forceinline__ void p0_weights(const Frame& F, int parts, bool dummy_cb = false) {
    LAS float* scr = (LAS float*)(F.lds + RING_OFF + F.wave * 16384);
    const int gw = F.vcu * NWAVES + F.wave, NGW = F.G * NWAVES;
    if (parts & 1)
    for (int it = gw; it < NL * TH_LAYER; it += NGW) {
        const int l = it / TH_LAYER; int r = it - l * TH_LAYER;
        GAS unsigned char* wl = F.ws + WS_W + (size_t)l * W_LAYER;
        const float* W; bf16* WT; int N, mode, site;
        if (r < 2 * TH_W13) { const int f = r / TH_W13; r -= f * TH_W13; W = in_ptr(I_W13) + (size_t)(l * 2 + f) * D * 2 * DFF; N = 2 * DFF; WT = (bf16*)(wl + WO_W13 + (size_t)f * 44 * MiB); mode = 1; site = f ? 2 : 0; }
        else { r -= 2 * TH_W13; W = in_ptr(I_WIN) + (size_t)l * D * INW; N = INW; WT = (bf16*)(wl + WO_WIN); mode = 2; site = 1; }
        bool f8 = (mode == 1) && (site == 2) && ((FP8_G4 >> l) & 1); int cbi;
        const int nblk = N / 32, kq = r / nblk, nb = r - kq * nblk, n0 = 32 * nb; int dst = n0;
        if (mode == 1) { const int bj = n0 >= DFF ? 1 : 0, j = n0 - bj * DFF; dst = 256 * (j >> 7) + 128 * bj + (j & 127); }
        else {
            if (FP8_ALL) { dst = n0 < 8704 ? n0 : (n0 < 8768 ? 14848 + (n0 - 8704) : 8704 + (n0 - 8768)); f8 = true; }
            else if (WIN_QF8) { if (n0 < 5120) dst = n0; else if (n0 < 8192) { dst = n0 - 5120; f8 = true; } else if (n0 < 8704) dst = 5120 + (n0 - 8192); else if (n0 < 8768) dst = 5632 + (n0 - 8704); else if (G1_BF16 && n0 >= 8768 + 2048 && n0 < 8768 + 4096) dst = WINB_PADEND + (n0 - 8768 - 2048); else if (G1_BF16 && n0 >= 8768 + 4096) { dst = 5120 + (n0 - 8768 - 4096); f8 = true; } else { dst = 3072 + (n0 - 8768); f8 = true; } }
            else { if (n0 < 8768) dst = n0; else { dst = n0 - 8768; f8 = true; } }
            if (f8) WT = (bf16*)(wl + WO_WIN8); }
        cbi = (mode == 2 && f8) ? WINB_ROWS + dst : dst;
        const float* shp = (const float*)(F.ws + WS_MOD) + (size_t)l * NB * MODW + (site == 0 ? 0 : site == 1 ? 6144 : 12288);
        p0_f32x16 cbacc;
#pragma unroll
        for (int r4 = 0; r4 < 16; ++r4) cbacc[r4] = 0.f;
        if (f8) {
#pragma unroll 1
            for (int j = 0; j < 4; ++j) transpose_item_cb<true>(W, D, N, WT, dst, 64 * (4 * kq + j), n0, (LAS unsigned*)scr, F.lane, shp, cbacc);
        } else {
#pragma unroll 1
            for (int j = 0; j < 4; ++j) transpose_item_cb<false>(W, D, N, WT, dst, 64 * (4 * kq + j), n0, (LAS unsigned*)scr, F.lane, shp, cbacc); }
        int* cbp = (int*)(F.ws + (dummy_cb ? WS_KN : WS_CB)) + (size_t)((l * 3 + site) * NB + 4 * (F.lane >> 5)) * CBW + cbi + (F.lane & 31);
#pragma unroll
        for (int r4 = 0; r4 < 4; ++r4) atomicAdd(cbp + (size_t)r4 * CBW, (int)__builtin_rintf(cbacc[r4] * pg8::CB_ENC));
    }
    if (parts & 2)
    for (int it = gw; it < NL * TL_LAYER; it += NGW) {
        const int l = it / TL_LAYER; int r = it - l * TL_LAYER;
        GAS unsigned char* wl = F.ws + WS_W + (size_t)l * W_LAYER;
        const float* W; bf16* WT; const float* ks = nullptr; int K, N, ldk = 0; float dummy[8]; bool tiled = false;
        bool f8w = false;
        if (r < 2 * TI_W2) { tiled = W2_TILED; const int f = r / TI_W2; r -= f * TI_W2; W = in_ptr(I_W2) + (size_t)(l * 2 + f) * DFF * D; K = DFF; N = D; WT = (bf16*)(wl + WO_W2 + (size_t)f * 22 * MiB); f8w = ((FP8_DN >> (2 * l + f)) & 1) != 0; }
        else if ((r -= 2 * TI_W2) < TI_LRUO) { W = in_ptr(I_LOUT) + (size_t)l * LW * D; K = LW; N = D; WT = (bf16*)(wl + WO_LRUO); ldk = YP; }
        else if ((r -= TI_LRUO) < TI_LRUO) { W = in_ptr(I_SCOUT) + (size_t)l * LW * D; K = LW; N = D; WT = (bf16*)(wl + WO_SCO); ldk = YP; }
        else if ((r -= TI_LRUO) < TI_UKV) { W = in_ptr(I_UKV) + (size_t)l * KVR * 4096; K = KVR; N = 4096; WT = (bf16*)(wl + WO_UKV); ks = in_ptr(I_KVG) + l * KVR; }
        else if ((r -= TI_UKV) < TI_DD) { W = in_ptr(I_MLAO) + (size_t)l * D * D; K = D; N = D; WT = (bf16*)(wl + WO_MLAO); ldk = YP; }
        else if ((r -= TI_DD) < TI_DD) { W = in_ptr(I_WO) + (size_t)l * D * D; K = D; N = D; WT = (bf16*)(wl + WO_WO); }
        else { r -= TI_DD; const int which = r / TI_WAX; r -= which * TI_WAX; const int g = r >> 3; r &= 7;
               W = in_ptr(which ? I_LWX : I_LWA) + ((size_t)l * 8 + g) * 16384; K = 128; N = 128; WT = (bf16*)(F.ws + WS_WAX) + ((size_t)(l * 2 + which) * 8 + g) * 16384; }
        const int nblk = N / 32, kb = r / nblk, nb = r - kb * nblk, n0 = 32 * nb;
        if (FP8_DN != 0 && f8w) transpose_item<false, true>(W, K, N, WT, n0, 64 * kb, n0, nullptr, scr, F.lane, nullptr, dummy);
        else transpose_item<false>(W, K, N, WT, n0, 64 * kb, n0, ks, scr, F.lane, nullptr, dummy, tiled, ldk);
    }
    if (parts & 2) { const int gt = (F.vcu * NWAVES + F.wave) * 64 + F.lane, NT = F.G * NWAVES * 64; constexpr int per = FP8_ALL ? 192 * D / 16 : (WINB_PADEND - WINB_REAL) * D * 2 / 16; constexpr size_t pbase = FP8_ALL ? WO_WIN8 + (size_t)14912 * D : WO_WIN + (size_t)WINB_REAL * D * 2;
      for (int i = gt; i < NL * per; i += NT) { const int l = i / per, j = i - l * per; *(GAS v4u*)(F.ws + WS_W + (size_t)l * W_LAYER + pbase + (size_t)j * 16) = (v4u){0u, 0u, 0u, 0u}; } }
    if (parts & 2) { const int gt = (F.vcu * NWAVES + F.wave) * 64 + F.lane, NT = F.G * NWAVES * 64; const int* pos = (const int*)in_ptr(I_POS); float* COS = (float*)(F.ws + WS_COS); float* SIN = (float*)(F.ws + WS_SIN);
      for (int i = gt; i < M * 32; i += NT) { const int row = i >> 5, j = i & 31; const float inv = __builtin_amdgcn_exp2f(-(float)j * (13.287712379549449f / 32.0f)); const float ang = (float)pos[row] * inv;
          const double t = (double)ang * 0.15915494309189535; const float fr = (float)(t - __builtin_rint(t)); COS[i] = __builtin_amdgcn_cosf(fr); SIN[i] = __builtin_amdgcn_sinf(fr); } }
}
__device__ __forceinline__ void p0_mod(const Frame& F) {
    LAS float* sc = (LAS float*)(F.lds + RING_OFF); LAS float* red = (LAS float*)(F.lds + RING_OFF + 65536);
    for (int i = F.tid; i < NB * D; i += NWAVES * 64) { const float c = in_ptr(I_C)[i]; sc[i] = c / (1.0f + __expf(-c)); }
    __syncthreads();
    float* MOD = (float*)(F.ws + WS_MOD);
    for (int task = blockIdx.x; task < NL * (MODW / 64); task += F.G) {
        const int l = task / (MODW / 64), cg = task - l * (MODW / 64);
        const float* Wp = in_ptr(I_ADAW) + ((size_t)l * D + 256 * F.wave) * MODW + 64 * cg + F.lane;
        float acc[8];
#pragma unroll
        for (int b = 0; b < 8; ++b) acc[b] = 0.f;
#pragma unroll 4
        for (int k4 = 0; k4 < 256; k4 += 4) {
            const float w0 = Wp[(size_t)(k4 + 0) * MODW], w1 = Wp[(size_t)(k4 + 1) * MODW], w2 = Wp[(size_t)(k4 + 2) * MODW], w3 = Wp[(size_t)(k4 + 3) * MODW];
#pragma unroll
            for (int b = 0; b < 8; ++b) { const f32x4 s4 = *(const LAS f32x4*)(sc + b * D + 256 * F.wave + k4); acc[b] += (s4[0] * w0 + s4[1] * w1) + (s4[2] * w2 + s4[3] * w3); }
        }
#pragma unroll
        for (int b = 0; b < 8; ++b) red[(F.wave * 8 + b) * 64 + F.lane] = acc[b];
        __syncthreads();
        { const int b = F.wave; float s = 0.f;
#pragma unroll
          for (int w = 0; w < 8; ++w) s += red[(w * 8 + b) * 64 + F.lane];
          MOD[((size_t)l * NB + b) * MODW + 64 * cg + F.lane] = s + in_ptr(I_ADAB)[(size_t)l * MODW + 64 * cg + F.lane]; }
        __syncthreads();
    }
}
__device__ __forceinline__ unsigned pk2h(float lo, float hi) { return pg8::pk2_f16(lo, hi); }
__device__ __forceinline__ void operand0_phase(const Frame& F, const float* xin, const float* g, const float* scale, bf16* out, pg8::ssq_t* ssq, bf16* xh) {
    const int gw = F.vcu * NWAVES + F.wave, NGW = F.G * NWAVES, rpw = (M + NGW - 1) / NGW;
    const int r0 = gw * rpw, r1 = (r0 + rpw < M) ? r0 + rpw : M;
    int curb = -1; f32x4 gp[8];
    for (int row = r0; row < r1; ++row) {
        const int b = row >> 11;
        if (b != curb) { curb = b;
#pragma unroll
            for (int j = 0; j < 8; ++j) { const f32x4 g4 = ((const f32x4*)g)[F.lane + 64 * j]; const f32x4 s4 = ((const f32x4*)(scale + (size_t)b * MODW))[F.lane + 64 * j]; gp[j] = g4 * (s4 + 1.0f); } }
        const f32x4* xr = (const f32x4*)(xin + (size_t)row * D) + F.lane;
        f32x4 v[8]; float ss = 0.f;
#pragma unroll
        for (int j = 0; j < 8; ++j) { v[j] = xr[64 * j]; ss += (v[j][0] * v[j][0] + v[j][1] * v[j][1]) + (v[j][2] * v[j][2] + v[j][3] * v[j][3]); }
        ss = wave_sum(ss); if (F.lane == 0) ssq[row] = pg8::ssq_enc(ss);
        unsigned long long* o8 = (unsigned long long*)(out + (size_t)row * D) + F.lane; unsigned long long* h8 = (unsigned long long*)(xh + (size_t)row * D) + F.lane;
#pragma unroll
        for (int j = 0; j < 8; ++j) { const f32x4 o = v[j] * gp[j]; o8[64 * j] = (unsigned long long)pk2(o[0], o[1]) | ((unsigned long long)pk2(o[2], o[3]) << 32);
            h8[64 * j] = (unsigned long long)pk2h(v[j][0], v[j][1]) | ((unsigned long long)pk2h(v[j][2], v[j][3]) << 32); }
    }
}
__device__ __forceinline__ void final_norm_phase(const Frame& F, const bf16* xh, float* out, const float* g) {
    const int gw = F.vcu * NWAVES + F.wave, NGW = F.G * NWAVES;
    f32x4 g4[8];
#pragma unroll
    for (int j = 0; j < 8; ++j) g4[j] = ((const f32x4*)g)[F.lane + 64 * j];
    for (int row = gw; row < M; row += NGW) {
        const unsigned long long* xr = (const unsigned long long*)(xh + (size_t)row * D) + F.lane; f32x4* orow = (f32x4*)(out + (size_t)row * D) + F.lane;
        f32x4 v[8]; float ss = 0.f;
#pragma unroll
        for (int j = 0; j < 8; ++j) { const unsigned long long hv = xr[64 * j]; const unsigned w0 = (unsigned)hv, w1 = (unsigned)(hv >> 32); v[j] = (f32x4){pg8::h_lo(w0), pg8::h_hi(w0), pg8::h_lo(w1), pg8::h_hi(w1)};
            ss += (v[j][0] * v[j][0] + v[j][1] * v[j][1]) + (v[j][2] * v[j][2] + v[j][3] * v[j][3]); }
        const float rinv = 1.0f / sqrtf(wave_sum(ss) * (1.0f / D) + EPS);
#pragma unroll
        for (int j = 0; j < 8; ++j) orow[64 * j] = v[j] * rinv * g4[j];
    }
}
__device__ __forceinline__ float softplus_f(float z) {
    const float zn = z > 0.f ? -z : z; const float x = __expf(zn); const float u = 1.0f + x; const float l1p = (u == 1.0f) ? x : __logf(u) * (x / (u - 1.0f));
    return (z > 0.f ? z : 0.f) + l1p; }
__device__ __forceinline__ void lru_unit(const Frame& F, int l, int gck, int g) {
    LAS unsigned char* xr = F.lds + RING_OFF;
    const bf16* X = (const bf16*)(F.ws + WS_LRUX);
    const size_t row0 = (size_t)gck * 128; const int ck = gck & 15;
    {
        const int c8 = F.tid & 15, tq = F.tid >> 4, ch0 = 128 * g + 8 * c8;
        float w[4][8], bias[8];
#pragma unroll
        for (int k = 0; k < 4; ++k) { const f32x4 a = *(const f32x4*)(in_ptr(I_LCW) + ((size_t)l * 4 + k) * LW + ch0), b = *(const f32x4*)(in_ptr(I_LCW) + ((size_t)l * 4 + k) * LW + ch0 + 4);
            w[k][0] = a[0]; w[k][1] = a[1]; w[k][2] = a[2]; w[k][3] = a[3]; w[k][4] = b[0]; w[k][5] = b[1]; w[k][6] = b[2]; w[k][7] = b[3]; }
        { const f32x4 a = *(const f32x4*)(in_ptr(I_LCB) + (size_t)l * LW + ch0), b = *(const f32x4*)(in_ptr(I_LCB) + (size_t)l * LW + ch0 + 4);
          bias[0] = a[0]; bias[1] = a[1]; bias[2] = a[2]; bias[3] = a[3]; bias[4] = b[0]; bias[5] = b[1]; bias[6] = b[2]; bias[7] = b[3]; }
        float xin[7][8];
#pragma unroll
        for (int i = 0; i < 7; ++i) { const int trow = 4 * tq + i - 3;
            if (128 * ck + trow >= 0) { const v4u raw = *(const GAS v4u*)(X + (size_t)((long)row0 + trow) * LW + ch0); unpack8(raw, xin[i]); }
            else {
#pragma unroll
                for (int e = 0; e < 8; ++e) xin[i][e] = 0.f; } }
#pragma unroll
        for (int j = 0; j < 4; ++j) { float o[8];
#pragma unroll
            for (int e = 0; e < 8; ++e) o[e] = bias[e] + (w[0][e] * xin[j][e] + w[1][e] * xin[j + 1][e]) + (w[2][e] * xin[j + 2][e] + w[3][e] * xin[j + 3][e]);
            *(LAS v4u*)(xr + (4 * tq + j) * 272 + 16 * c8) = pack8(o); }
    }
    __syncthreads();
    const int fr = F.lane & 15, fq = F.lane >> 4, ch = 16 * F.wave + fr, cg = 128 * g + ch;
    bf16x8 bwa[4], bwx[4];
    { const bf16* WA = (const bf16*)(F.ws + WS_WAX) + ((size_t)(l * 2 + 0) * 8 + g) * 16384 + (size_t)ch * 128 + 8 * fq;
      const bf16* WX = (const bf16*)(F.ws + WS_WAX) + ((size_t)(l * 2 + 1) * 8 + g) * 16384 + (size_t)ch * 128 + 8 * fq;
#pragma unroll
      for (int ks = 0; ks < 4; ++ks) { bwa[ks] = *(const bf16x8*)(WA + 32 * ks); bwx[ks] = *(const bf16x8*)(WX + 32 * ks); } }
    f32x4 accr[8], acci[8];
#pragma unroll
    for (int mt = 0; mt < 8; ++mt) { accr[mt] = (f32x4){0.f, 0.f, 0.f, 0.f}; acci[mt] = (f32x4){0.f, 0.f, 0.f, 0.f};
#pragma unroll
        for (int ks = 0; ks < 4; ++ks) { const bf16x8 a = *(const LAS bf16x8*)(xr + (16 * mt + fr) * 272 + (32 * ks + 8 * fq) * 2);
            accr[mt] = __builtin_amdgcn_mfma_f32_16x16x32_bf16(a, bwa[ks], accr[mt], 0, 0, 0);
            acci[mt] = __builtin_amdgcn_mfma_f32_16x16x32_bf16(a, bwx[ks], acci[mt], 0, 0, 0); } }
    const float ba = in_ptr(I_LBA)[(size_t)l * LW + cg], bx = in_ptr(I_LBX)[(size_t)l * LW + cg];
    const float Lc2 = -8.0f * 1.4426950408889634f * softplus_f(-in_ptr(I_LAM)[(size_t)l * LW + cg]);
    bf16* R = (bf16*)(F.ws + WS_R); bf16* GX = (bf16*)(F.ws + WS_GX);
    float At = 1.f, Bt = 0.f;
#pragma unroll
    for (int mt = 0; mt < 8; ++mt) { float A4 = 1.f, B4 = 0.f;
#pragma unroll
        for (int e = 0; e < 4; ++e) { const int tl = 16 * mt + 4 * fq + e;
            const float r = pg8::fast_sigmoid(accr[mt][e] + ba), ii = pg8::fast_sigmoid(acci[mt][e] + bx);
            const float xv = bf2f(*(const LAS unsigned short*)(xr + tl * 272 + ch * 2));
            const unsigned short rb = (unsigned short)f2bf(r), gb = (unsigned short)f2bf(ii * xv);
            R[(row0 + tl) * LW + cg] = rb; GX[(row0 + tl) * LW + cg] = gb;
            const float a = __builtin_amdgcn_exp2f(Lc2 * bf2f(rb)); const float bb = sqrtf(fmaxf(1.0f - a * a, 0.f)) * bf2f(gb);
            A4 = a * A4; B4 = a * B4 + bb; }
#pragma unroll
        for (int q = 0; q < 4; ++q) { const float Aq = __shfl(A4, fr + 16 * q), Bq = __shfl(B4, fr + 16 * q); Bt = Aq * Bt + Bq; At = Aq * At; } }
    if (fq == 0) { float* AGG = (float*)(F.ws + WS_AGG) + ((size_t)gck * LW + cg) * 2; AGG[0] = At; AGG[1] = Bt; }
    __syncthreads();
}
__device__ __forceinline__ void lru_scan_unit(const Frame& F, int l, int gck, int hf) {
    const int c = 512 * hf + F.tid, b = gck >> 4, ck = gck & 15;
    const float* AGG = (const float*)(F.ws + WS_AGG);
    float h = 0.f;
    for (int j = 0; j < ck; ++j) { const float2 ab = *(const float2*)(AGG + ((size_t)(b * 16 + j) * LW + c) * 2); h = ab.x * h + ab.y; }
    const float Lc2 = -8.0f * 1.4426950408889634f * softplus_f(-in_ptr(I_LAM)[(size_t)l * LW + c]);
    const bf16* R = (const bf16*)(F.ws + WS_R) + (size_t)gck * 128 * LW + c; const bf16* GX = (const bf16*)(F.ws + WS_GX) + (size_t)gck * 128 * LW + c;
    const bf16* GT = (const bf16*)(F.ws + WS_LRUG) + (size_t)gck * 128 * LW + c; bf16* Y = (bf16*)(F.ws + WS_YLRU) + (size_t)gck * 128 * YP + c;
    for (int t0 = 0; t0 < 128; t0 += 8) { unsigned short rr[8], gg[8], tt[8];
#pragma unroll
        for (int i = 0; i < 8; ++i) { rr[i] = R[(size_t)(t0 + i) * LW]; gg[i] = GX[(size_t)(t0 + i) * LW]; tt[i] = GT[(size_t)(t0 + i) * LW]; }
#pragma unroll
        for (int i = 0; i < 8; ++i) { const float a = __builtin_amdgcn_exp2f(Lc2 * bf2f(rr[i])); const float bb = sqrtf(fmaxf(1.0f - a * a, 0.f)) * bf2f(gg[i]); h = a * h + bb;
            Y[(size_t)(t0 + i) * YP] = (unsigned short)f2bf(h * bf2f(tt[i])); } }
}
__device__ __forceinline__ void sc_phase(const Frame& F, int l) {
    const int gt = (F.vcu * NWAVES + F.wave) * 64 + F.lane, NT = F.G * NWAVES * 64;
    const bf16* SB = (const bf16*)(F.ws + WS_SCB); const bf16* SC = (const bf16*)(F.ws + WS_SCC); const bf16* SX = (const bf16*)(F.ws + WS_SCX); bf16* Y = (bf16*)(F.ws + WS_YSC);
    for (int idx = gt; idx < (M / 8) * (LW / 8); idx += NT) {
        const int c8 = idx & 127, tg = idx >> 7, row0 = 8 * tg, s0 = row0 & (SEQ - 1), ch0 = 8 * c8;
        float w[3][8];
#pragma unroll
        for (int k = 0; k < 3; ++k) { const f32x4 a = *(const f32x4*)(in_ptr(I_SCW) + ((size_t)l * 3 + k) * LW + ch0), b = *(const f32x4*)(in_ptr(I_SCW) + ((size_t)l * 3 + k) * LW + ch0 + 4);
            w[k][0] = a[0]; w[k][1] = a[1]; w[k][2] = a[2]; w[k][3] = a[3]; w[k][4] = b[0]; w[k][5] = b[1]; w[k][6] = b[2]; w[k][7] = b[3]; }
        float cx[10][8];
#pragma unroll
        for (int i = 0; i < 10; ++i) {
            if (s0 + i - 2 >= 0) { float a[8], b[8]; unpack8(*(const GAS v4u*)(SC + (size_t)(row0 + i - 2) * LW + ch0), a); unpack8(*(const GAS v4u*)(SX + (size_t)(row0 + i - 2) * LW + ch0), b);
#pragma unroll
                for (int e = 0; e < 8; ++e) cx[i][e] = a[e] * b[e]; }
            else {
#pragma unroll
                for (int e = 0; e < 8; ++e) cx[i][e] = 0.f; } }
#pragma unroll
        for (int j = 0; j < 8; ++j) { float bb[8], o[8]; unpack8(*(const GAS v4u*)(SB + (size_t)(row0 + j) * LW + ch0), bb);
#pragma unroll
            for (int e = 0; e < 8; ++e) o[e] = bb[e] * ((w[0][e] * cx[j][e] + w[1][e] * cx[j + 1][e]) + w[2][e] * cx[j + 2][e]);
            *(GAS v4u*)(Y + (size_t)(row0 + j) * YP + ch0) = pack8(o); }
    }
}
__device__ __forceinline__ void rope8(bf16* p, const float* cs, const float* sn) {
    float x1[8], x2[8], o1[8], o2[8]; unpack8(*(const GAS v4u*)p, x1); unpack8(*(const GAS v4u*)(p + 32), x2);
    const f32x4 c0 = *(const f32x4*)cs, c1 = *(const f32x4*)(cs + 4), s0 = *(const f32x4*)sn, s1 = *(const f32x4*)(sn + 4);
#pragma unroll
    for (int e = 0; e < 8; ++e) { const float c = e < 4 ? c0[e & 3] : c1[e & 3], s = e < 4 ? s0[e & 3] : s1[e & 3]; o1[e] = x1[e] * c - x2[e] * s; o2[e] = x2[e] * c + x1[e] * s; }
    *(GAS v4u*)p = pack8(o1); *(GAS v4u*)(p + 32) = pack8(o2);
}
__device__ __forceinline__ void rope_phase(const Frame& F) {
    const int gt = (F.vcu * NWAVES + F.wave) * 64 + F.lane, NT = F.G * NWAVES * 64;
    const float* COS = (const float*)(F.ws + WS_COS); const float* SIN = (const float*)(F.ws + WS_SIN);
    bf16* Q = (bf16*)(F.ws + WS_Q); bf16* KP = (bf16*)(F.ws + WS_KPE);
    for (int idx = gt; idx < M * 16 * 4; idx += NT) { const int row = idx >> 6, hh = (idx >> 2) & 15, j = idx & 3;
        rope8(Q + (size_t)row * 3072 + hh * 192 + 128 + 8 * j, COS + (size_t)row * 32 + 8 * j, SIN + (size_t)row * 32 + 8 * j); }
    for (int idx = gt; idx < M * 4; idx += NT) { const int row = idx >> 2, j = idx & 3;
        rope8(KP + (size_t)row * 64 + 8 * j, COS + (size_t)row * 32 + 8 * j, SIN + (size_t)row * 32 + 8 * j); }
}
struct Args { const float* in[24]; float* out; unsigned char* ws; int ph_lo, ph_hi; };
#ifndef P0P
#define P0P 3
#endif
#ifndef REP_G2
#define REP_G2 1
#endif
#ifndef REP_G5
#define REP_G5 1
#endif
#ifndef REP_PRO
#define REP_PRO 1
#endif
#ifndef REVK_FFN
#define REVK_FFN false
#endif
#ifndef ACT_TILED
#define ACT_TILED false
#endif
#ifndef G3P
#define G3P 3
#endif
#ifndef REP_ATT
#define REP_ATT 1
#endif
#ifndef REP_BAR
#define REP_BAR 1
#endif
#ifndef PH_MASK
#define PH_MASK 0xFFFFu
#endif
#define EN(j) (((PH_MASK) >> (j)) & 1u)
__global__ void __launch_bounds__(NWAVES * 64, 2) hybrid_fwd(Args args) {
    extern __shared__ __attribute__((aligned(16))) unsigned char lds[];
    Frame F;
    F.lds = (LAS unsigned char*)lds;
    F.MISC = (volatile LAS unsigned*)(F.lds + MISC_OFF);
    F.tid = threadIdx.x; F.lane = F.tid & 63; F.wave = __builtin_amdgcn_readfirstlane(F.tid >> 6);
    F.G = gridDim.x; { const int bx = blockIdx.x; F.vcu = (F.G % 8 == 0) ? (bx % 8) * (F.G / 8) + bx / 8 : bx; }
    F.out = nullptr; F.ws = nullptr; F.ctl = (gu32*)(args.ws + WS_CTL);
    for (int u = F.tid; u < (LDS_BYTES - LDSCTL_OFF) / 4; u += NWAVES * 64) ((LAS unsigned*)(F.lds + LDSCTL_OFF))[u] = 0u;
    __syncthreads();
    XcdBarrier bar; bar.bar = (unsigned*)(F.ctl + CW_BAR); bar.x = 0; bar.st = nullptr;
    if (MK_N_LAUNCHES == 1) bar = xcd_barrier_post((unsigned*)(F.ctl + CW_BAR), F.MISC + 8);
    const int lo = args.ph_lo, hi = args.ph_hi;
#define IN(k) (lo <= (k) && (k) < hi)
#define PHASE_FRAME() Frame P = F; { unsigned m1_ = ~0u; asm volatile("" : "+s"(m1_)); int t_ = F.wave * 64 + (int)__builtin_amdgcn_mbcnt_hi(m1_, __builtin_amdgcn_mbcnt_lo(m1_, 0u)); asm volatile("" : "+v"(t_)); P.tid = t_; P.lane = t_ & 63; P.out = (GAS float*)karg_ptr(24); P.ws = karg_ptr(25); }
#define SEAM(k) do { if (IN(k) && IN((k) + 1)) { if (MK_N_LAUNCHES == 1) { for (int rb_ = 0; rb_ < REP_BAR; ++rb_) { XcdBarrier b_ = bar; GAS unsigned* bp_ = (GAS unsigned*)bar.bar; asm volatile("" : "+s"(bp_)); b_.bar = (unsigned*)bp_; xcd_barrier(b_); } }     } } while (0)
#define HN ((bf16*)(P.ws + WS_HN))
#define XH ((bf16*)(P.ws + WS_XH))
#define A8 ((unsigned char*)(P.ws + WS_A8))
#define ACT ((bf16*)(P.ws + WS_ACT))
#define MERGED ((bf16*)(P.ws + WS_MERGED))
#define ring (F.lds + RING_OFF)
#define MODL(l_) ((const float*)(P.ws + WS_MOD) + (size_t)(l_) * NB * MODW)
#define NORMG(l_, s_) (in_ptr(I_NORMG) + ((size_t)(l_) * 3 + (s_)) * D)
#define SSQN(l_, s_) ((pg8::ssq_t*)(P.ws + WS_SSQN) + ((size_t)(l_) * 3 + (s_)) * M)
#define CBV(l_, s_) ((const int*)(P.ws + WS_CB) + ((size_t)(l_) * 3 + (s_)) * NB * CBW)

    if (EN(12) && IN(0)) { PHASE_FRAME(); p0_mod(P); p0_weights(P, 2);
        for (int i = P.vcu * (NWAVES * 64) + P.tid; i < NL * 4 * M; i += P.G * (NWAVES * 64)) ((GAS pg8::ssq_t*)(P.ws + WS_SSQN))[i] = 0ull;
        SEAM(0); }
    if (EN(13) && IN(1)) { PHASE_FRAME(); if (P0P & 1) for (int rep_ = 0; rep_ < REP_PRO; ++rep_) { p0_weights(P, 1, rep_ + 1 < REP_PRO); __syncthreads(); } if (P0P & 2) operand0_phase(P, in_ptr(I_X), NORMG(0, 0), MODL(0) + 2048, HN, SSQN(0, 0), XH); SEAM(1); }

    for (int l = 0; l < NL; ++l) {
        const int pb = 2 + PPL * l;
#define wl (P.ws + WS_W + (size_t)l * W_LAYER)
#define mod MODL(l)
#define xin0 ((l == 0) ? in_ptr(I_X) : (const float*)P.out)
#define ssq ((pg8::ssq_t*)(P.ws + WS_SSQ) + (size_t)l * M)
#define UP_CALL(F8IN, O8, Wp, SITE) do { pg8::Gemm g{(F8IN) ? (const bf16*)A8 : (const bf16*)HN, (const bf16*)(Wp), M, 2 * DFF, (F8IN) ? D / 2 : D}; \
            pg8::EpiSwiglu<ACT_TILED, (O8)> E{ACT, DFF, SSQN(l, SITE), CBV(l, SITE), CBW, EPS, (F8IN) ? 1.0f / 64.0f : 1.0f}; \
            pg8::gemm_phase<pg8::EpiSwiglu<ACT_TILED, (O8)>, pg8::StaticOrder, true, true, false, false, false, (F8IN)>(ring, g, S, E, P.wave); } while (0)
        if (EN(0) && IN(pb + 0)) { PHASE_FRAME(); pg8::StaticOrder S; S.init(M, 2 * DFF, P.G, (int)blockIdx.x);
            constexpr bool o0 = fp8_dn(0, 0), o1 = fp8_dn(1, 0);
            if (o0 == o1) UP_CALL(false, o0, wl + WO_W13, 0); else if (l == 0) UP_CALL(false, o0, wl + WO_W13, 0); else UP_CALL(false, o1, wl + WO_W13, 0);
            SEAM(pb + 0); }
#define DN_SC(F8) ((F8) ? 1.0f / (64.0f * pg8::ACT8_SC) : 1.0f)
#define G2_CALL(F8) do { pg8::Gemm g{ACT, (const bf16*)(wl + WO_W2), M, D, (F8) ? DFF / 2 : DFF}; pg8::EpiResid<true, true> E{XH, mod + 4096, HN, NORMG(l, 1), mod + 8192, SSQN(l, 1), A8, MODW, 0.5f * DN_SC(F8)}; \
            pg8::gemm_phase<pg8::EpiResid<true, true>, pg8::PanelOrder, true, true, false, false, false, (F8)>(ring, g, S, E, P.wave); } while (0)
        if (EN(1) && IN(pb + 1)) { PHASE_FRAME(); pg8::PanelOrder S; S.init(P.G, (int)blockIdx.x);
            constexpr bool d0 = fp8_dn(0, 0), d1 = fp8_dn(1, 0);
            if (d0 == d1) G2_CALL(d0); else if (l == 0) G2_CALL(d0); else G2_CALL(d1);
            SEAM(pb + 1); }
        if (EN(2) && IN(pb + 2)) { PHASE_FRAME();
            if (G3P & 1) {
                pg8::Gemm g{(const bf16*)A8, (const bf16*)(wl + WO_WIN8), M, WINF_ROWS, D / 2}; pg8::StaticOrder S; S.init(M, WINF_ROWS, P.G, (int)blockIdx.x);
                pg8::EpiWin<(FP8_ALL ? 2 : 1), (bool)WIN_QF8> E{(bf16*)(P.ws + WS_LRUX), (bf16*)(P.ws + WS_LRUG), (bf16*)(P.ws + WS_SCB), (bf16*)(P.ws + WS_SCC), (bf16*)(P.ws + WS_SCX), (bf16*)(P.ws + WS_Q), (bf16*)(P.ws + WS_KVLAT), (bf16*)(P.ws + WS_GATES), (bf16*)(P.ws + WS_KPE), ssq, SSQN(l, 1), CBV(l, 1), CBW, EPS};
                pg8::gemm_phase<pg8::EpiWin<(FP8_ALL ? 2 : 1), (bool)WIN_QF8>, pg8::StaticOrder, true, true, false, false, false, true>(ring, g, S, E, P.wave); }
            if ((G3P & 2) && !FP8_ALL) {
                pg8::Gemm g{HN, (const bf16*)(wl + WO_WIN), M, WINB_ROWS, D}; pg8::StaticOrder S; S.init(M, WINB_ROWS, P.G, (int)blockIdx.x);
                pg8::EpiWin<0, (bool)WIN_QF8> E{(bf16*)(P.ws + WS_LRUX), (bf16*)(P.ws + WS_LRUG), (bf16*)(P.ws + WS_SCB), (bf16*)(P.ws + WS_SCC), (bf16*)(P.ws + WS_SCX), (bf16*)(P.ws + WS_Q), (bf16*)(P.ws + WS_KVLAT), (bf16*)(P.ws + WS_GATES), (bf16*)(P.ws + WS_KPE), ssq, SSQN(l, 1), CBV(l, 1), CBW, EPS};
                pg8::gemm_phase<pg8::EpiWin<0, (bool)WIN_QF8>, pg8::StaticOrder, true, true>(ring, g, S, E, P.wave); }
            SEAM(pb + 2); }
        if (EN(3) && IN(pb + 3)) { PHASE_FRAME();
            for (int u = P.vcu; u < 128 * 8; u += P.G) lru_unit(P, l, u >> 3, u & 7);
            sc_phase(P, l);
            rope_phase(P);
            { pg8::Gemm g{(const bf16*)(P.ws + WS_KVLAT), (const bf16*)(wl + WO_UKV), M, 4096, KVR}; pg8::StaticOrder S; S.init(M, 4096, P.G, (int)blockIdx.x);
              pg8::EpiKV E{(bf16*)(P.ws + WS_KN), (bf16*)(P.ws + WS_V), ssq, EPS}; pg8::gemm_phase<pg8::EpiKV, pg8::StaticOrder, true, true>(ring, g, S, E, P.wave); }
            SEAM(pb + 3);
        }
        if (EN(4) && IN(pb + 4)) { PHASE_FRAME();
            for (int u = P.vcu; u < 128 * 2; u += P.G) lru_scan_unit(P, l, u >> 1, u & 1);
            for (int rep_ = 0; rep_ < REP_ATT; ++rep_)
            for (int item = P.vcu; item < 256; item += P.G) { const int bh = item >> 1, s = item & 1;
#pragma unroll 1
                for (int i = 0; i < 4; ++i) { const int base = 2 * s + (i >> 1), qb = (i & 1) ? 7 - base : base;
                    att::attn_unit(bh >> 4, bh & 15, qb, (const bf16*)(P.ws + WS_Q), (const bf16*)(P.ws + WS_KN), (const bf16*)(P.ws + WS_KPE), (const bf16*)(P.ws + WS_V), (bf16*)(P.ws + WS_ATT), (LAS char*)ring, P.wave); } }
            __syncthreads();
            SEAM(pb + 4);
        }
        if (EN(5) && IN(pb + 5)) { PHASE_FRAME();
            pg8::PanelOrder S; S.init(P.G, (int)blockIdx.x); const bf16* GT = (const bf16*)(P.ws + WS_GATES);
#ifndef MERGE3
#define MERGE3 1
#endif
            if (MERGE3) { pg8::Gemm g{(const bf16*)(P.ws + WS_YCAT), (const bf16*)(wl + WO_WCAT), M, D, YP}; pg8::EpiMerge3 E{MERGED, (const unsigned char*)GT, 6144}; static_assert(GATES_U8 && MERGE3, "the u8 gate store is read by the fused merge GEMM only"); pg8::gemm_phase<pg8::EpiMerge3, pg8::PanelOrder, true, true>(ring, g, S, E, P.wave); }
            else {
            { pg8::Gemm g{(const bf16*)(P.ws + WS_YLRU), (const bf16*)(wl + WO_LRUO), M, D, LW, YP}; pg8::EpiMerge<true> E{MERGED, GT, 6144}; pg8::gemm_phase<pg8::EpiMerge<true>, pg8::PanelOrder, true, true>(ring, g, S, E, P.wave); }
            { pg8::Gemm g{(const bf16*)(P.ws + WS_YSC), (const bf16*)(wl + WO_SCO), M, D, LW, YP}; pg8::EpiMerge<false> E{MERGED, GT + 2048, 6144}; pg8::gemm_phase<pg8::EpiMerge<false>, pg8::PanelOrder, true, true>(ring, g, S, E, P.wave); }
            { pg8::Gemm g{(const bf16*)(P.ws + WS_ATT), (const bf16*)(wl + WO_MLAO), M, D, D, YP}; pg8::EpiMerge<false> E{MERGED, GT + 4096, 6144}; pg8::gemm_phase<pg8::EpiMerge<false>, pg8::PanelOrder, true, true>(ring, g, S, E, P.wave); }
            }
            SEAM(pb + 5);
        }
        if (EN(6) && IN(pb + 6)) { PHASE_FRAME(); pg8::Gemm g{MERGED, (const bf16*)(wl + WO_WO), M, D, D}; pg8::PanelOrder S; S.init(P.G, (int)blockIdx.x);
            pg8::EpiResid<true, (FP8_G4 != 0)> E{XH, mod + 10240, HN, NORMG(l, 2), mod + 14336, SSQN(l, 2), A8, MODW, 1.0f}; pg8::gemm_phase<pg8::EpiResid<true, (FP8_G4 != 0)>, pg8::PanelOrder, true, true>(ring, g, S, E, P.wave); SEAM(pb + 6); }
        if (EN(7) && IN(pb + 7)) { PHASE_FRAME(); pg8::StaticOrder S; S.init(M, 2 * DFF, P.G, (int)blockIdx.x);
            constexpr bool u0 = (FP8_G4 & 1) != 0, u1 = (FP8_G4 & 2) != 0, o0 = fp8_dn(0, 1), o1 = fp8_dn(1, 1);
            if (u0 == u1 && o0 == o1) UP_CALL(u0, o0, wl + WO_W13 + 44 * MiB, 2); else if (l == 0) UP_CALL(u0, o0, wl + WO_W13 + 44 * MiB, 2); else UP_CALL(u1, o1, wl + WO_W13 + 44 * MiB, 2);
            SEAM(pb + 7); }
        if (EN(8) && IN(pb + 8)) { PHASE_FRAME(); pg8::PanelOrder S; S.init(P.G, (int)blockIdx.x); static_assert(NL == 2, "per-layer fp8 flags are written out for two layers");
            if (l + 1 < NL) { constexpr bool f8 = fp8_dn(0, 1); pg8::Gemm g{ACT, (const bf16*)(wl + WO_W2 + 22 * MiB), M, D, f8 ? DFF / 2 : DFF};
                pg8::EpiResid<true> E{XH, mod + 16384, HN, NORMG(l + 1, 0), MODL(l + 1) + 2048, SSQN(l + 1, 0), nullptr, MODW, 0.5f * DN_SC(f8)}; pg8::gemm_phase<pg8::EpiResid<true>, pg8::PanelOrder, true, true, false, false, false, f8>(ring, g, S, E, P.wave); }
            else { constexpr bool f8 = fp8_dn(1, 1); pg8::Gemm g{ACT, (const bf16*)(wl + WO_W2 + 22 * MiB), M, D, f8 ? DFF / 2 : DFF};
                if (REP_G5 > 1) { pg8::EpiNull E0{(float*)(P.ws + WS_AGG)}; pg8::gemm_phase<pg8::EpiNull, pg8::PanelOrder, true, true, false, false, false, f8>(ring, g, S, E0, P.wave); }
                pg8::EpiResid<false> E{XH, mod + 16384, nullptr, nullptr, nullptr, nullptr, nullptr, MODW, 0.5f * DN_SC(f8)}; pg8::gemm_phase<pg8::EpiResid<false>, pg8::PanelOrder, true, true, false, false, false, f8>(ring, g, S, E, P.wave); }
            SEAM(pb + 8); }
    }
    if (EN(14) && IN(N_PHASES - 1)) { PHASE_FRAME(); final_norm_phase(P, XH, (float*)P.out, in_ptr(I_FING)); }
#undef IN
#undef SEAM
#undef HN
#undef XH
#undef A8
#undef ACT
#undef MERGED
#undef ring
#undef wl
#undef mod
#undef xin0
#undef ssq
}

extern "C" void kernel_launch(void* const* d_in, const int* in_sizes, int n_in, void* d_out, int out_size, void* d_ws, size_t ws_size, hipStream_t stream) {
    static int grid = 0;
    if (grid == 0) {
        if (n_in != 24 || in_sizes[0] != M * D || out_size != M * D || ws_size < WS_END) { fprintf(stderr, "kernel_launch: shape/workspace mismatch (n_in %d, in0 %d, out %d, ws %zu < %zu); nothing launched\n", n_in, n_in > 0 ? in_sizes[0] : -1, out_size, ws_size, (size_t)WS_END); grid = -1; return; }
        int dev = 0, cus = 0, per_cu = 0;
        if (hipGetDevice(&dev) != hipSuccess || hipDeviceGetAttribute(&cus, hipDeviceAttributeMultiprocessorCount, dev) != hipSuccess) { fprintf(stderr, "kernel_launch: device query failed\n"); grid = -1; return; }
        if (hipFuncSetAttribute((const void*)hybrid_fwd, hipFuncAttributeMaxDynamicSharedMemorySize, LDS_BYTES) != hipSuccess) { fprintf(stderr, "kernel_launch: hipFuncSetAttribute failed\n"); grid = -1; return; }
        if (hipOccupancyMaxActiveBlocksPerMultiprocessor(&per_cu, (const void*)hybrid_fwd, NWAVES * 64, LDS_BYTES) != hipSuccess || per_cu < 1) fprintf(stderr, "kernel_launch: note: occupancy query reports %d workgroups per CU\n", per_cu);
        (void)hipGetLastError();
        grid = cus;
    }
    if (grid < 0) return;
    if (hipMemsetAsync((char*)d_ws + WS_CTL, 0, CTL_ZERO_BYTES, stream) != hipSuccess) { fprintf(stderr, "kernel_launch: hipMemsetAsync failed\n"); return; }
    Args a{};
    for (int i = 0; i < 24; ++i) a.in[i] = (const float*)d_in[i];
    a.out = (float*)d_out; a.ws = (unsigned char*)d_ws;
#if MK_N_LAUNCHES == 1
    a.ph_lo = 0; a.ph_hi = N_PHASES;
    hipLaunchKernelGGL(hybrid_fwd, dim3(grid), dim3(NWAVES * 64), LDS_BYTES, stream, a);
#else
    for (int p = 0; p < N_PHASES; ++p) { a.ph_lo = p; a.ph_hi = p + 1; hipLaunchKernelGGL(hybrid_fwd, dim3(grid), dim3(NWAVES * 64), LDS_BYTES, stream, a); }
#endif
    const hipError_t le = hipPeekAtLastError();
    if (le != hipSuccess) fprintf(stderr, "kernel_launch: launch failed: %s\n", hipGetErrorName(le));
}
```

Before: 6.805 ms.

## Switch fp8 input-projection and second FFN up GEMMs to int8 MFMA with RMS scaling

```diff
diff --git a/kernel.hip b/kernel.hip
--- a/kernel.hip
+++ b/kernel.hip
@@ -2,6 +2,8 @@
 #include <cstdio>
 #include <cstdint>
 #define MK_N_LAUNCHES 1
+#define G1_BF16 0
+#define FP8_G4 3
 #ifndef G1_BF16
 #define G1_BF16 1
 #endif
@@ -81,10 +83,21 @@
 __device__ __forceinline__ u32x2 pack8_fp8(const f32x4 a, const f32x4 b) {
     unsigned w0 = 0, w1 = 0; w0 = __builtin_amdgcn_cvt_pk_fp8_f32(sat8(a[0]), sat8(a[1]), w0, false); w0 = __builtin_amdgcn_cvt_pk_fp8_f32(sat8(a[2]), sat8(a[3]), w0, true);
     w1 = __builtin_amdgcn_cvt_pk_fp8_f32(sat8(b[0]), sat8(b[1]), w1, false); w1 = __builtin_amdgcn_cvt_pk_fp8_f32(sat8(b[2]), sat8(b[3]), w1, true); return (u32x2){w0, w1}; }
+constexpr float A8_CLIP = 6.0f;
+__device__ __forceinline__ float a8_rms(ssq_t prev) { return __builtin_sqrtf(ssq_dec(prev) * (1.0f / 2048.0f) + 1e-20f); }
+__device__ __forceinline__ float a8_scale(ssq_t prev) { return a8_rms(prev) * (A8_CLIP / 127.0f); }
+__device__ __forceinline__ float a8_inv(ssq_t prev) { return (127.0f / A8_CLIP) * __builtin_amdgcn_rcpf(a8_rms(prev)); }
+__device__ __forceinline__ unsigned pk4_i8(float a, float b, float c, float d) {
+    unsigned w = 0u;
+    w = __builtin_amdgcn_cvt_pk_u8_f32(__builtin_amdgcn_fmed3f(__builtin_rintf(a), -127.0f, 127.0f) + 128.0f, 0, w); w = __builtin_amdgcn_cvt_pk_u8_f32(__builtin_amdgcn_fmed3f(__builtin_rintf(b), -127.0f, 127.0f) + 128.0f, 1, w);
+    w = __builtin_amdgcn_cvt_pk_u8_f32(__builtin_amdgcn_fmed3f(__builtin_rintf(c), -127.0f, 127.0f) + 128.0f, 2, w); w = __builtin_amdgcn_cvt_pk_u8_f32(__builtin_amdgcn_fmed3f(__builtin_rintf(d), -127.0f, 127.0f) + 128.0f, 3, w);
+    return w ^ 0x80808080u; }
+__device__ __forceinline__ u32x2 pack8_i8(const f32x4 a, const f32x4 b) { return (u32x2){pk4_i8(a[0], a[1], a[2], a[3]), pk4_i8(b[0], b[1], b[2], b[3])}; }
+__device__ __forceinline__ f32x4 i2f(const f32x4 bits) { return __builtin_convertvector(__builtin_bit_cast(i32x4, bits), f32x4); }
 constexpr float ACT8_SC = 8.0f;
-template <bool TILED, bool O8 = false> struct EpiSwiglu {
+template <bool TILED, bool O8 = false, bool I8IN = false> struct EpiSwiglu {
     static constexpr bool PERM = true, AFTER_DRAIN = false;
-    bf16_t* O; int ldc; const ssq_t* ssq; const int* cb; int cbstride; float eps; float dsc;
+    bf16_t* O; int ldc; const ssq_t* ssq; const int* cb; int cbstride; float eps; float dsc; const ssq_t* ssqp; const float* wsc;
     __device__ __forceinline__ void operator()(f32x4 (&acc)[2][2][4][2], const Unit& u, int wr, int wc, int fr, int fq) const {
         const int row0 = u.pm * BM + wr * 64 + fr, lc = wc * 32 + 8 * fq, col0 = u.pn * HALF + lc;
         const int* cbp = cb + (size_t)(u.pm >> 3) * cbstride + u.pn * BM + lc;
@@ -99,7 +112,12 @@
             for (int m = 0; m < 4; ++m) { const int row = row0 + ai * HALF + m * 16;
                 bf16_t* rowp = TILED ? O + ((size_t)u.pm * (ldc / 64) + 2 * u.pn + (wc >> 1)) * (BM * 64) + (size_t)(row - u.pm * BM) * 64 + (wc & 1) * 32 + 8 * fq
                                     : O + (size_t)row * ldc + col0;
-                const float ri = __builtin_amdgcn_rsqf(ssq_dec(ssq[row]) * (1.0f / 2048.0f) + eps) * dsc;
+                float ri = __builtin_amdgcn_rsqf(ssq_dec(ssq[row]) * (1.0f / 2048.0f) + eps) * dsc;
+                if constexpr (I8IN) { ri *= a8_scale(ssqp[row]) * wsc[0];
+#pragma unroll
+                    for (int bj = 0; bj < 2; ++bj)
+#pragma unroll
+                        for (int n = 0; n < 2; ++n) acc[ai][bj][m][n] = i2f(acc[ai][bj][m][n]); }
                 f32x4 r0, r1;
 #pragma unroll
                 for (int e = 0; e < 4; ++e) { const float g0 = acc[ai][0][m][0][e] * ri + cv[0][0][e], g1 = acc[ai][0][m][1][e] * ri + cv[0][1][e];
@@ -120,7 +138,7 @@
 __device__ __forceinline__ u32x4 pack8_f16(const f32x4 a, const f32x4 b) { u32x4 w; w[0] = pk2_f16(a[0], a[1]); w[1] = pk2_f16(a[2], a[3]); w[2] = pk2_f16(b[0], b[1]); w[3] = pk2_f16(b[2], b[3]); return w; }
 template <bool NEXT, bool F8 = false> struct EpiResid {
     static constexpr bool PERM = true, AFTER_DRAIN = false;
-    bf16_t* X; const float* gate; bf16_t* An; const float* gn; const float* scn; ssq_t* ssqn; unsigned char* A8; int gstride; float s;
+    bf16_t* X; const float* gate; bf16_t* An; const float* gn; const float* scn; ssq_t* ssqn; unsigned char* A8; int gstride; float s; const ssq_t* ssqp;
     __device__ __forceinline__ void operator()(f32x4 (&acc)[2][2][4][2], const Unit& u, int wr, int wc, int fr, int fq) const {
         const int row0 = u.pm * BM + wr * 64 + fr, col0 = u.pn * BM + wc * 32 + 8 * fq;
         const unsigned cofs = (unsigned)((u.pm >> 3) * gstride + col0);
@@ -131,7 +149,10 @@
             for (int mm = 0; mm < 2; ++mm)
 #pragma unroll
                 for (int bj = 0; bj < 2; ++bj) xw[mm][bj] = *(const u32x4*)(X + (size_t)(e0 + (unsigned)(ai * HALF + (mb + mm) * 16) * 2048u + bj * HALF));
-            float ss[2] = {0.f, 0.f};
+            float ss[2] = {0.f, 0.f}, qs[2] = {0.f, 0.f};
+            if (NEXT && F8) {
+#pragma unroll
+                for (int mm = 0; mm < 2; ++mm) qs[mm] = a8_inv(ssqp[row0 + ai * HALF + (mb + mm) * 16]); }
 #pragma unroll
             for (int bj = 0; bj < 2; ++bj) { f32x4 gv[2], nv[2];
 #pragma unroll
@@ -143,7 +164,7 @@
                     *(u32x4*)(X + (size_t)off) = pack8_f16(a, b);
                     if (NEXT) { ss[mm] += ((a[0] * a[0] + a[1] * a[1]) + (a[2] * a[2] + a[3] * a[3])) + ((b[0] * b[0] + b[1] * b[1]) + (b[2] * b[2] + b[3] * b[3]));
                         const f32x4 an = a * nv[0], bn = b * nv[1]; *(u32x4*)(An + (size_t)off) = pack8_bf16(an, bn);
-                        if (F8) *(u32x2*)(A8 + (size_t)off) = pack8_fp8(an, bn); } } }
+                        if (F8) *(u32x2*)(A8 + (size_t)off) = pack8_i8(an * qs[mm], bn * qs[mm]); } } }
             if (NEXT) {
 #pragma unroll
                 for (int mm = 0; mm < 2; ++mm) { float t = ss[mm]; t += __shfl_xor(t, 16); t += __shfl_xor(t, 32); if (fq == 0) ssq_add(ssqn + row0 + ai * HALF + (mb + mm) * 16, t); } }
@@ -152,7 +173,7 @@
 };
 template <int MODE, bool QF8> struct EpiWin {
     static constexpr bool PERM = true, AFTER_DRAIN = false;
-    bf16_t *LRUX, *LRUG, *SCB, *SCC, *SCX, *Q, *KVLAT, *GATES, *KPE; ssq_t* ssq; const ssq_t* ssqn; const int* cb; int cbstride; float eps;
+    bf16_t *LRUX, *LRUG, *SCB, *SCC, *SCX, *Q, *KVLAT, *GATES, *KPE; ssq_t* ssq; const ssq_t* ssqn; const int* cb; int cbstride; float eps; const ssq_t* ssqp; const float* wsc;
     __device__ __forceinline__ void operator()(f32x4 (&acc)[2][2][4][2], const Unit& u, int wr, int wc, int fr, int fq) const {
         const int t = u.pn; bf16_t* base; int pitch, cbs, act = 0;
         if (MODE == 0) { const int tq = QF8 ? 20 : 32;
@@ -179,7 +200,7 @@
             if (t < tg) { base = Q; pitch = 3072; cbs = 256 * t; }
             else { base = GATES; pitch = 6144; cbs = 256 * (t - tg) + ((G1_BF16 && t >= tg + 8) ? 2048 : 0); act = 2; }
         }
-        const float dsc = MODE >= 1 ? (1.0f / 64.0f) : 1.0f;
+        const float dsc = MODE == 1 ? wsc[0] : (MODE == 2 ? (1.0f / 64.0f) : 1.0f);
         const int row0 = u.pm * BM + wr * 64 + fr;
         bf16_t* p0 = base + (size_t)row0 * pitch + cbs + wc * 32 + 8 * fq;
         const size_t rstep = (size_t)16 * pitch;
@@ -203,7 +224,12 @@
         for (int ai = 0; ai < 2; ++ai)
 #pragma unroll
             for (int m = 0; m < 4; ++m) { bf16_t* rowp = p0 + (size_t)(ai * 8 + m) * rstep;
-                const float ri = __builtin_amdgcn_rsqf(ssq_dec(ssqn[row0 + ai * HALF + m * 16]) * (1.0f / 2048.0f) + eps) * dsc;
+                float ri = __builtin_amdgcn_rsqf(ssq_dec(ssqn[row0 + ai * HALF + m * 16]) * (1.0f / 2048.0f) + eps) * dsc;
+                if (MODE == 1) { ri *= a8_scale(ssqp[row0 + ai * HALF + m * 16]);
+#pragma unroll
+                    for (int bj = 0; bj < 2; ++bj)
+#pragma unroll
+                        for (int n = 0; n < 2; ++n) acc[ai][bj][m][n] = i2f(acc[ai][bj][m][n]); }
                 f32x4 v[2][2];
 #pragma unroll
                 for (int bj = 0; bj < 2; ++bj)
@@ -321,7 +347,7 @@
 };
 template <bool F> struct FragA_ { bf16x8 v[4][2]; }; template <> struct FragA_<true> { v8i_t v[4]; };
 template <bool F> struct FragB_ { bf16x8 v[2][2]; }; template <> struct FragB_<true> { v8i_t v[2]; };
-template <class Epi, class Sched, bool ALIGN_EPI = false, bool SP2 = false, bool REVK = false, bool ATILED = false, bool BTILED = false, bool FP8 = false>
+template <class Epi, class Sched, bool ALIGN_EPI = false, bool SP2 = false, bool REVK = false, bool ATILED = false, bool BTILED = false, bool FP8 = false, bool I8 = false>
 __device__ __forceinline__ void gemm_phase(PG8_LAS unsigned char* lds, const Gemm g, const Sched S, const Epi E, int wave_id) {
     unsigned m1_ = ~0u; asm volatile("" : "+s"(m1_)); int tid_ = wave_id * 64 + (int)__builtin_amdgcn_mbcnt_hi(m1_, __builtin_amdgcn_mbcnt_lo(m1_, 0u)); asm volatile("" : "+v"(tid_));
     const int tid = tid_, wid = __builtin_amdgcn_readfirstlane(tid >> 6), lane = tid & 63, wr = wid >> 2, wc = wid & 3, fr = lane & 15, fq = lane >> 4;
@@ -349,7 +375,8 @@
         if constexpr (FP8) { _Pragma("unroll") for (int m = 0; m < 4; ++m) _Pragma("unroll") for (int n = 0; n < 2; ++n) \
             asm volatile("v_mfma_scale_f32_16x16x128_f8f6f4 %0, %1, %2, %0, %3, %3 op_sel_hi:[0,0,0]" : "+v"(acc[ai][bj][m][n]) : "v"(Bt.v[n]), "v"(At.v[m]), "v"(sc_one)); } \
         else { _Pragma("unroll") for (int m = 0; m < 4; ++m) _Pragma("unroll") for (int n = 0; n < 2; ++n) _Pragma("unroll") for (int k = 0; k < 2; ++k) \
-            acc[ai][bj][m][n] = __builtin_amdgcn_mfma_f32_16x16x32_bf16(Bt.v[n][k], At.v[m][k], acc[ai][bj][m][n], 0, 0, 0); } \
+            { if constexpr (I8) acc[ai][bj][m][n] = __builtin_bit_cast(f32x4, __builtin_amdgcn_mfma_i32_16x16x64_i8(__builtin_bit_cast(v4i_t, Bt.v[n][k]), __builtin_bit_cast(v4i_t, At.v[m][k]), __builtin_bit_cast(v4i_t, acc[ai][bj][m][n]), 0, 0, 0)); \
+              else acc[ai][bj][m][n] = __builtin_amdgcn_mfma_f32_16x16x32_bf16(Bt.v[n][k], At.v[m][k], acc[ai][bj][m][n], 0, 0, 0); } } \
         __builtin_amdgcn_s_setprio(0); } while (0)
 #define PG8_WAIT_V(n) asm volatile("s_waitcnt vmcnt(" #n ")" ::: "memory")
 #define PG8_WAIT_L(n) asm volatile("s_waitcnt lgkmcnt(" #n ")" ::: "memory")
@@ -632,6 +659,7 @@
 constexpr size_t WS_CTL = 0, CTL_ZERO_BYTES = 4 * MiB;
 constexpr size_t WS_SSQ = 12 * MiB + 768 * 1024;
 constexpr size_t WS_SSQN = 12 * MiB;
+constexpr size_t WS_WSC = 32768;
 constexpr size_t WS_CB = 1 * MiB;
 constexpr size_t WS_MOD = 4 * MiB;
 constexpr size_t WS_COS = 6 * MiB, WS_SIN = 8 * MiB;
@@ -817,7 +845,7 @@
 }
 typedef float p0_f32x16 __attribute__((ext_vector_type(16)));
 template <bool F8>
-__device__ __forceinline__ void transpose_item_cb(const float* W, int K, int N, bf16* WT, int dst_row0, int k0, int n0, LAS unsigned* scr, int lane, const float* shp, p0_f32x16& acc) {
+__device__ __forceinline__ void transpose_item_cb(const float* W, int K, int N, bf16* WT, int dst_row0, int k0, int n0, LAS unsigned* scr, int lane, const float* shp, p0_f32x16& acc, float isw = 0.f) {
     const int h = lane >> 5, n = lane & 31;
     float v[32];
     const GAS float* wp = (const GAS float*)W + (size_t)(k0 + 32 * h) * N + n0 + n;
@@ -838,8 +866,7 @@
         acc = __builtin_amdgcn_mfma_f32_32x32x16_bf16(__builtin_bit_cast(bf16x8, a), __builtin_bit_cast(bf16x8, b), acc, 0, 0, 0); }
     if constexpr (F8) {
 #pragma unroll
-        for (int t = 0; t < 8; ++t) { unsigned x = 0; x = __builtin_amdgcn_cvt_pk_fp8_f32(pg8::sat8(v[4 * t] * 64.f), pg8::sat8(v[4 * t + 1] * 64.f), x, false); x = __builtin_amdgcn_cvt_pk_fp8_f32(pg8::sat8(v[4 * t + 2] * 64.f), pg8::sat8(v[4 * t + 3] * 64.f), x, true);
-            scr[(8 * h + t) * 33 + n] = x; }
+        for (int t = 0; t < 8; ++t) scr[(8 * h + t) * 33 + n] = pg8::pk4_i8(v[4 * t] * isw, v[4 * t + 1] * isw, v[4 * t + 2] * isw, v[4 * t + 3] * isw);
         LDS_WAIT(); asm volatile("" ::: "memory");
         const int c = lane & 3;
 #pragma unroll
@@ -889,7 +916,7 @@
         for (int r4 = 0; r4 < 16; ++r4) cbacc[r4] = 0.f;
         if (f8) {
 #pragma unroll 1
-            for (int j = 0; j < 4; ++j) transpose_item_cb<true>(W, D, N, WT, dst, 64 * (4 * kq + j), n0, (LAS unsigned*)scr, F.lane, shp, cbacc);
+            for (int j = 0; j < 4; ++j) transpose_item_cb<true>(W, D, N, WT, dst, 64 * (4 * kq + j), n0, (LAS unsigned*)scr, F.lane, shp, cbacc, ((const GAS float*)(F.ws + WS_WSC))[(l * 2 + (mode == 1 ? 1 : 0)) * 2 + 1]);
         } else {
 #pragma unroll 1
             for (int j = 0; j < 4; ++j) transpose_item_cb<false>(W, D, N, WT, dst, 64 * (4 * kq + j), n0, (LAS unsigned*)scr, F.lane, shp, cbacc); }
@@ -920,6 +947,15 @@
     if (parts & 2) { const int gt = (F.vcu * NWAVES + F.wave) * 64 + F.lane, NT = F.G * NWAVES * 64; const int* pos = (const int*)in_ptr(I_POS); float* COS = (float*)(F.ws + WS_COS); float* SIN = (float*)(F.ws + WS_SIN);
       for (int i = gt; i < M * 32; i += NT) { const int row = i >> 5, j = i & 31; const float inv = __builtin_amdgcn_exp2f(-(float)j * (13.287712379549449f / 32.0f)); const float ang = (float)pos[row] * inv;
           const double t = (double)ang * 0.15915494309189535; const float fr = (float)(t - __builtin_rint(t)); COS[i] = __builtin_amdgcn_cosf(fr); SIN[i] = __builtin_amdgcn_sinf(fr); } }
+}
+__device__ __forceinline__ void p0_wscale(const Frame& F) {
+    if ((int)blockIdx.x < NL * 2 && F.wave == 0) { const int l = (int)blockIdx.x >> 1, which = (int)blockIdx.x & 1;
+        const float* W = which ? in_ptr(I_W13) + (size_t)(l * 2 + 1) * D * 2 * DFF : in_ptr(I_WIN) + (size_t)l * D * INW;
+        float s = 0.f;
+#pragma unroll 8
+        for (int i = 0; i < 64; ++i) { const float w = W[i * 64 + F.lane]; s += w * w; }
+        s = wave_sum(s);
+        if (F.lane == 0) { const float sw = 4.0f * sqrtf(s * (1.0f / 4096.0f) + 1e-30f) * (1.0f / 127.0f); GAS float* o = (GAS float*)(F.ws + WS_WSC) + ((size_t)l * 2 + which) * 2; o[0] = sw; o[1] = 1.0f / sw; } }
 }
 __device__ __forceinline__ void p0_mod(const Frame& F) {
     LAS float* sc = (LAS float*)(F.lds + RING_OFF); LAS float* red = (LAS float*)(F.lds + RING_OFF + 65536);
@@ -1159,9 +1195,10 @@
 #define MODL(l_) ((const float*)(P.ws + WS_MOD) + (size_t)(l_) * NB * MODW)
 #define NORMG(l_, s_) (in_ptr(I_NORMG) + ((size_t)(l_) * 3 + (s_)) * D)
 #define SSQN(l_, s_) ((pg8::ssq_t*)(P.ws + WS_SSQN) + ((size_t)(l_) * 3 + (s_)) * M)
+#define WSCP(l_, w_) ((const float*)(P.ws + WS_WSC) + ((size_t)(l_) * 2 + (w_)) * 2)
 #define CBV(l_, s_) ((const int*)(P.ws + WS_CB) + ((size_t)(l_) * 3 + (s_)) * NB * CBW)
 
-    if (EN(12) && IN(0)) { PHASE_FRAME(); p0_mod(P); p0_weights(P, 2);
+    if (EN(12) && IN(0)) { PHASE_FRAME(); p0_wscale(P); p0_mod(P); p0_weights(P, 2);
         for (int i = P.vcu * (NWAVES * 64) + P.tid; i < NL * 4 * M; i += P.G * (NWAVES * 64)) ((GAS pg8::ssq_t*)(P.ws + WS_SSQN))[i] = 0ull;
         SEAM(0); }
     if (EN(13) && IN(1)) { PHASE_FRAME(); if (P0P & 1) for (int rep_ = 0; rep_ < REP_PRO; ++rep_) { p0_weights(P, 1, rep_ + 1 < REP_PRO); __syncthreads(); } if (P0P & 2) operand0_phase(P, in_ptr(I_X), NORMG(0, 0), MODL(0) + 2048, HN, SSQN(0, 0), XH); SEAM(1); }
@@ -1173,14 +1210,14 @@
 #define xin0 ((l == 0) ? in_ptr(I_X) : (const float*)P.out)
 #define ssq ((pg8::ssq_t*)(P.ws + WS_SSQ) + (size_t)l * M)
 #define UP_CALL(F8IN, O8, Wp, SITE) do { pg8::Gemm g{(F8IN) ? (const bf16*)A8 : (const bf16*)HN, (const bf16*)(Wp), M, 2 * DFF, (F8IN) ? D / 2 : D}; \
-            pg8::EpiSwiglu<ACT_TILED, (O8)> E{ACT, DFF, SSQN(l, SITE), CBV(l, SITE), CBW, EPS, (F8IN) ? 1.0f / 64.0f : 1.0f}; \
-            pg8::gemm_phase<pg8::EpiSwiglu<ACT_TILED, (O8)>, pg8::StaticOrder, true, true, false, false, false, (F8IN)>(ring, g, S, E, P.wave); } while (0)
+            pg8::EpiSwiglu<ACT_TILED, (O8), (F8IN)> E{ACT, DFF, SSQN(l, SITE), CBV(l, SITE), CBW, EPS, 1.0f, SSQN(l, (SITE) - 1 < 0 ? 0 : (SITE) - 1), WSCP(l, 1)};     \
+            pg8::gemm_phase<pg8::EpiSwiglu<ACT_TILED, (O8), (F8IN)>, pg8::StaticOrder, true, true, false, false, false, false, (F8IN)>(ring, g, S, E, P.wave); } while (0)
         if (EN(0) && IN(pb + 0)) { PHASE_FRAME(); pg8::StaticOrder S; S.init(M, 2 * DFF, P.G, (int)blockIdx.x);
             constexpr bool o0 = fp8_dn(0, 0), o1 = fp8_dn(1, 0);
             if (o0 == o1) UP_CALL(false, o0, wl + WO_W13, 0); else if (l == 0) UP_CALL(false, o0, wl + WO_W13, 0); else UP_CALL(false, o1, wl + WO_W13, 0);
             SEAM(pb + 0); }
 #define DN_SC(F8) ((F8) ? 1.0f / (64.0f * pg8::ACT8_SC) : 1.0f)
-#define G2_CALL(F8) do { pg8::Gemm g{ACT, (const bf16*)(wl + WO_W2), M, D, (F8) ? DFF / 2 : DFF}; pg8::EpiResid<true, true> E{XH, mod + 4096, HN, NORMG(l, 1), mod + 8192, SSQN(l, 1), A8, MODW, 0.5f * DN_SC(F8)}; \
+#define G2_CALL(F8) do { pg8::Gemm g{ACT, (const bf16*)(wl + WO_W2), M, D, (F8) ? DFF / 2 : DFF}; pg8::EpiResid<true, true> E{XH, mod + 4096, HN, NORMG(l, 1), mod + 8192, SSQN(l, 1), A8, MODW, 0.5f * DN_SC(F8), SSQN(l, 0)}; \
             pg8::gemm_phase<pg8::EpiResid<true, true>, pg8::PanelOrder, true, true, false, false, false, (F8)>(ring, g, S, E, P.wave); } while (0)
         if (EN(1) && IN(pb + 1)) { PHASE_FRAME(); pg8::PanelOrder S; S.init(P.G, (int)blockIdx.x);
             constexpr bool d0 = fp8_dn(0, 0), d1 = fp8_dn(1, 0);
@@ -1189,11 +1226,11 @@
         if (EN(2) && IN(pb + 2)) { PHASE_FRAME();
             if (G3P & 1) {
                 pg8::Gemm g{(const bf16*)A8, (const bf16*)(wl + WO_WIN8), M, WINF_ROWS, D / 2}; pg8::StaticOrder S; S.init(M, WINF_ROWS, P.G, (int)blockIdx.x);
-                pg8::EpiWin<(FP8_ALL ? 2 : 1), (bool)WIN_QF8> E{(bf16*)(P.ws + WS_LRUX), (bf16*)(P.ws + WS_LRUG), (bf16*)(P.ws + WS_SCB), (bf16*)(P.ws + WS_SCC), (bf16*)(P.ws + WS_SCX), (bf16*)(P.ws + WS_Q), (bf16*)(P.ws + WS_KVLAT), (bf16*)(P.ws + WS_GATES), (bf16*)(P.ws + WS_KPE), ssq, SSQN(l, 1), CBV(l, 1), CBW, EPS};
-                pg8::gemm_phase<pg8::EpiWin<(FP8_ALL ? 2 : 1), (bool)WIN_QF8>, pg8::StaticOrder, true, true, false, false, false, true>(ring, g, S, E, P.wave); }
+                pg8::EpiWin<(FP8_ALL ? 2 : 1), (bool)WIN_QF8> E{(bf16*)(P.ws + WS_LRUX), (bf16*)(P.ws + WS_LRUG), (bf16*)(P.ws + WS_SCB), (bf16*)(P.ws + WS_SCC), (bf16*)(P.ws + WS_SCX), (bf16*)(P.ws + WS_Q), (bf16*)(P.ws + WS_KVLAT), (bf16*)(P.ws + WS_GATES), (bf16*)(P.ws + WS_KPE), ssq, SSQN(l, 1), CBV(l, 1), CBW, EPS, SSQN(l, 0), WSCP(l, 0)};
+                pg8::gemm_phase<pg8::EpiWin<(FP8_ALL ? 2 : 1), (bool)WIN_QF8>, pg8::StaticOrder, true, true, false, false, false, false, true>(ring, g, S, E, P.wave); }
             if ((G3P & 2) && !FP8_ALL) {
                 pg8::Gemm g{HN, (const bf16*)(wl + WO_WIN), M, WINB_ROWS, D}; pg8::StaticOrder S; S.init(M, WINB_ROWS, P.G, (int)blockIdx.x);
-                pg8::EpiWin<0, (bool)WIN_QF8> E{(bf16*)(P.ws + WS_LRUX), (bf16*)(P.ws + WS_LRUG), (bf16*)(P.ws + WS_SCB), (bf16*)(P.ws + WS_SCC), (bf16*)(P.ws + WS_SCX), (bf16*)(P.ws + WS_Q), (bf16*)(P.ws + WS_KVLAT), (bf16*)(P.ws + WS_GATES), (bf16*)(P.ws + WS_KPE), ssq, SSQN(l, 1), CBV(l, 1), CBW, EPS};
+                pg8::EpiWin<0, (bool)WIN_QF8> E{(bf16*)(P.ws + WS_LRUX), (bf16*)(P.ws + WS_LRUG), (bf16*)(P.ws + WS_SCB), (bf16*)(P.ws + WS_SCC), (bf16*)(P.ws + WS_SCX), (bf16*)(P.ws + WS_Q), (bf16*)(P.ws + WS_KVLAT), (bf16*)(P.ws + WS_GATES), (bf16*)(P.ws + WS_KPE), ssq, SSQN(l, 1), CBV(l, 1), CBW, EPS, nullptr, nullptr};
                 pg8::gemm_phase<pg8::EpiWin<0, (bool)WIN_QF8>, pg8::StaticOrder, true, true>(ring, g, S, E, P.wave); }
             SEAM(pb + 2); }
         if (EN(3) && IN(pb + 3)) { PHASE_FRAME();
@@ -1228,17 +1265,17 @@
             SEAM(pb + 5);
         }
         if (EN(6) && IN(pb + 6)) { PHASE_FRAME(); pg8::Gemm g{MERGED, (const bf16*)(wl + WO_WO), M, D, D}; pg8::PanelOrder S; S.init(P.G, (int)blockIdx.x);
-            pg8::EpiResid<true, (FP8_G4 != 0)> E{XH, mod + 10240, HN, NORMG(l, 2), mod + 14336, SSQN(l, 2), A8, MODW, 1.0f}; pg8::gemm_phase<pg8::EpiResid<true, (FP8_G4 != 0)>, pg8::PanelOrder, true, true>(ring, g, S, E, P.wave); SEAM(pb + 6); }
+            pg8::EpiResid<true, (FP8_G4 != 0)> E{XH, mod + 10240, HN, NORMG(l, 2), mod + 14336, SSQN(l, 2), A8, MODW, 1.0f, SSQN(l, 1)}; pg8::gemm_phase<pg8::EpiResid<true, (FP8_G4 != 0)>, pg8::PanelOrder, true, true>(ring, g, S, E, P.wave); SEAM(pb + 6); }
         if (EN(7) && IN(pb + 7)) { PHASE_FRAME(); pg8::StaticOrder S; S.init(M, 2 * DFF, P.G, (int)blockIdx.x);
             constexpr bool u0 = (FP8_G4 & 1) != 0, u1 = (FP8_G4 & 2) != 0, o0 = fp8_dn(0, 1), o1 = fp8_dn(1, 1);
             if (u0 == u1 && o0 == o1) UP_CALL(u0, o0, wl + WO_W13 + 44 * MiB, 2); else if (l == 0) UP_CALL(u0, o0, wl + WO_W13 + 44 * MiB, 2); else UP_CALL(u1, o1, wl + WO_W13 + 44 * MiB, 2);
             SEAM(pb + 7); }
         if (EN(8) && IN(pb + 8)) { PHASE_FRAME(); pg8::PanelOrder S; S.init(P.G, (int)blockIdx.x); static_assert(NL == 2, "per-layer fp8 flags are written out for two layers");
             if (l + 1 < NL) { constexpr bool f8 = fp8_dn(0, 1); pg8::Gemm g{ACT, (const bf16*)(wl + WO_W2 + 22 * MiB), M, D, f8 ? DFF / 2 : DFF};
-                pg8::EpiResid<true> E{XH, mod + 16384, HN, NORMG(l + 1, 0), MODL(l + 1) + 2048, SSQN(l + 1, 0), nullptr, MODW, 0.5f * DN_SC(f8)}; pg8::gemm_phase<pg8::EpiResid<true>, pg8::PanelOrder, true, true, false, false, false, f8>(ring, g, S, E, P.wave); }
+                pg8::EpiResid<true> E{XH, mod + 16384, HN, NORMG(l + 1, 0), MODL(l + 1) + 2048, SSQN(l + 1, 0), nullptr, MODW, 0.5f * DN_SC(f8), nullptr}; pg8::gemm_phase<pg8::EpiResid<true>, pg8::PanelOrder, true, true, false, false, false, f8>(ring, g, S, E, P.wave); }
             else { constexpr bool f8 = fp8_dn(1, 1); pg8::Gemm g{ACT, (const bf16*)(wl + WO_W2 + 22 * MiB), M, D, f8 ? DFF / 2 : DFF};
                 if (REP_G5 > 1) { pg8::EpiNull E0{(float*)(P.ws + WS_AGG)}; pg8::gemm_phase<pg8::EpiNull, pg8::PanelOrder, true, true, false, false, false, f8>(ring, g, S, E0, P.wave); }
-                pg8::EpiResid<false> E{XH, mod + 16384, nullptr, nullptr, nullptr, nullptr, nullptr, MODW, 0.5f * DN_SC(f8)}; pg8::gemm_phase<pg8::EpiResid<false>, pg8::PanelOrder, true, true, false, false, false, f8>(ring, g, S, E, P.wave); }
+                pg8::EpiResid<false> E{XH, mod + 16384, nullptr, nullptr, nullptr, nullptr, nullptr, MODW, 0.5f * DN_SC(f8), nullptr}; pg8::gemm_phase<pg8::EpiResid<false>, pg8::PanelOrder, true, true, false, false, false, f8>(ring, g, S, E, P.wave); }
             SEAM(pb + 8); }
     }
     if (EN(14) && IN(N_PHASES - 1)) { PHASE_FRAME(); final_norm_phase(P, XH, (float*)P.out, in_ptr(I_FING)); }
```

Result: faster. 6.225 ms (-8.5%).
